# Optimization experiments

Measured on AMD Instinct MI355X. Metric: run time of the kernel, lower is better.

The kernel has to match this reference:

```python
"""One inference step of a 4-layer hybrid streaming encoder trunk (chunk-causal, CHUNK = 64).

Layer i uses token mixer (i mod 2): even layers = chunked band attention with a learned,
clipped relative-position bias (own chunk + 8 previous chunks); odd layers = Mamba-2 SSD
(grouped B/C, depthwise causal conv on x/B/C, chunked scan, SiLU gate, grouped RMSNorm).
Every layer is followed by a dense squared-ReLU MLP. Post-norm DeepNorm residuals:
x <- LayerNorm(ALPHA * x + sublayer(x)).

Inputs
  x_prompt    (BATCH, SEQ, D_MODEL)           first SEQ frames of new streams, positions 0..SEQ-1
  x_sample    (DEC_BATCH, DEC_SEQ, D_MODEL)   next frames of running streams, positions PAST_LEN..
  cache_k, cache_v (N_ATT_LAYERS, DEC_BATCH, min(WIN, PAST_LEN), N_HEADS, HEAD_DIM)
              newest K/V rows of the past still inside the 8-chunk left band
  state_ssm   (N_SSM_LAYERS, DEC_BATCH, SSM_HEADS, SSM_HEAD_DIM, D_STATE)  SSD recurrent state
  state_conv  (N_SSM_LAYERS, DEC_BATCH, CONV_WIDTH - 1, CONV_CH)          last x/B/C conv inputs
  then the weights (stacked per mixer type / per layer).

Output tuple
  y_prompt      (BATCH, SEQ, D_MODEL)
  y_sample      (DEC_BATCH, DEC_SEQ, D_MODEL)
  k_prompt      (N_ATT_LAYERS, BATCH, min(WIN, SEQ), N_HEADS, HEAD_DIM)   band K rows left by the prompt
  v_prompt      (N_ATT_LAYERS, BATCH, min(WIN, SEQ), N_HEADS, HEAD_DIM)
  ssm_prompt    (N_SSM_LAYERS, BATCH, SSM_HEADS, SSM_HEAD_DIM, D_STATE)
  conv_prompt   (N_SSM_LAYERS, BATCH, CONV_WIDTH - 1, CONV_CH)
  k_sample      (N_ATT_LAYERS, DEC_BATCH, DEC_SEQ, N_HEADS, HEAD_DIM)     new K rows of the sample frames
  v_sample      (N_ATT_LAYERS, DEC_BATCH, DEC_SEQ, N_HEADS, HEAD_DIM)
  ssm_sample    (N_SSM_LAYERS, DEC_BATCH, SSM_HEADS, SSM_HEAD_DIM, D_STATE)
  conv_sample   (N_SSM_LAYERS, DEC_BATCH, CONV_WIDTH - 1, CONV_CH)
"""
import math
import jax, jax.numpy as jnp
from jax import lax

D_MODEL = 1024
BATCH = 32
SEQ = 2048
DEPTH = 4
DEC_BATCH = 32
DEC_SEQ = 64
PAST_LEN = 4096

CHUNK = 64
N_LEFT_CHUNKS = 8
WIN = N_LEFT_CHUNKS * CHUNK
BAND = WIN + CHUNK
N_HEADS = 16
HEAD_DIM = D_MODEL // N_HEADS
REL_CLIP = 256
SSM_EXPAND = 2
D_INNER = SSM_EXPAND * D_MODEL
SSM_HEAD_DIM = 64
SSM_HEADS = D_INNER // SSM_HEAD_DIM
SSM_GROUPS = 8
HEADS_PER_GROUP = SSM_HEADS // SSM_GROUPS
D_STATE = 128
CONV_WIDTH = 4
CONV_CH = D_INNER + 2 * SSM_GROUPS * D_STATE
SSD_CHUNK = 64
D_FF = 4 * D_MODEL
N_ATT_LAYERS = (DEPTH + 1) // 2
N_SSM_LAYERS = DEPTH // 2
ALPHA = (2 * DEPTH) ** 0.25
BETA = (8 * DEPTH) ** -0.25
LN_EPS = 1e-5
RMS_EPS = 1e-5
NEG_INF = -1e30


def _layer_norm(x, g, b):
    xf = x.astype(jnp.float32)
    mu = jnp.mean(xf, axis=-1, keepdims=True)
    var = jnp.mean(jnp.square(xf - mu), axis=-1, keepdims=True)
    return ((xf - mu) * lax.rsqrt(var + LN_EPS) * g + b).astype(x.dtype)


def _band_attention(q, k, v, k_past, v_past, rel_table):
    """q,k,v: (B,T,H,Dh) new frames (first new frame is chunk-aligned);
    k_past,v_past: (B,P,H,Dh) newest P <= WIN past rows. Each query chunk attends to
    its own chunk and the 8 previous chunks, plus a per-head clipped relative bias."""
    bsz, t = q.shape[0], q.shape[1]
    p = k_past.shape[1]
    n_chunks = -(-t // CHUNK)
    pad_new = n_chunks * CHUNK - t
    qp = jnp.pad(q, ((0, 0), (0, pad_new), (0, 0), (0, 0)))
    kv_pad = ((0, 0), (WIN - p, pad_new), (0, 0), (0, 0))
    kbuf = jnp.pad(jnp.concatenate([k_past.astype(k.dtype), k], axis=1), kv_pad)
    vbuf = jnp.pad(jnp.concatenate([v_past.astype(v.dtype), v], axis=1), kv_pad)
    j = jnp.arange(BAND)
    r = jnp.arange(CHUNK)
    rel = jnp.clip(WIN + r[:, None] - j[None, :], -REL_CLIP, REL_CLIP) + REL_CLIP
    bias = rel_table[:, rel].astype(jnp.float32)
    scale = HEAD_DIM ** -0.5

    def one_chunk(c):
        start = c * CHUNK
        qc = lax.dynamic_slice_in_dim(qp, start, CHUNK, axis=1)
        kc = lax.dynamic_slice_in_dim(kbuf, start, BAND, axis=1)
        vc = lax.dynamic_slice_in_dim(vbuf, start, BAND, axis=1)
        s = jnp.einsum('bqhd,bkhd->bhqk', qc, kc).astype(jnp.float32) * scale + bias
        kidx = start + j
        valid = (kidx >= WIN - p) & (kidx < WIN + t)
        s = jnp.where(valid, s, NEG_INF)
        w = jax.nn.softmax(s, axis=-1).astype(vc.dtype)
        return jnp.einsum('bhqk,bkhd->bqhd', w, vc)

    out = lax.map(one_chunk, jnp.arange(n_chunks))
    out = jnp.moveaxis(out, 0, 1).reshape(bsz, n_chunks * CHUNK, N_HEADS, HEAD_DIM)
    return out[:, :t]


def _attention_mixer(x, k_past, v_past, w_qkv, rel_table, w_o):
    bsz, t, _ = x.shape
    qkv = (x @ w_qkv).reshape(bsz, t, 3, N_HEADS, HEAD_DIM)
    q, k, v = qkv[:, :, 0], qkv[:, :, 1], qkv[:, :, 2]
    o = _band_attention(q, k, v, k_past, v_past, rel_table)
    return (o.reshape(bsz, t, D_MODEL) @ w_o).astype(x.dtype), k, v


def _ssd_scan(xs, dt, a, bm, cm, h0):
    """Exact per-token SSD recurrence h_t = exp(dt_t a) h_{t-1} + dt_t x_t B_t^T, y_t = h_t C_t,
    evaluated in blocks of SSD_CHUNK. xs (B,T,G,R,P), dt (B,T,G,R), a (G,R),
    bm/cm (B,T,G,N), h0 (B,G,R,P,N). Zero-padded steps (dt = 0) leave the state unchanged."""
    bsz, t = xs.shape[0], xs.shape[1]
    n_chunks = -(-t // SSD_CHUNK)
    pad = n_chunks * SSD_CHUNK - t

    def to_chunks(u):
        u = jnp.pad(u, [(0, 0), (0, pad)] + [(0, 0)] * (u.ndim - 2))
        u = u.reshape((bsz, n_chunks, SSD_CHUNK) + u.shape[2:])
        return jnp.moveaxis(u, 1, 0)

    causal = jnp.tril(jnp.ones((SSD_CHUNK, SSD_CHUNK), dtype=bool))

    def step(h, inp):
        xc, dtc, bc, cc = inp
        cum = jnp.cumsum(dtc * a, axis=1)
        seg = cum[:, :, None] - cum[:, None, :]
        decay = jnp.exp(jnp.where(causal[None, :, :, None, None], seg, -jnp.inf))
        cb = jnp.einsum('btgn,bsgn->btsg', cc, bc)
        y = jnp.einsum('btsg,btsgr,bsgr,bsgrp->btgrp', cb, decay, dtc, xc)
        y = y + jnp.einsum('btgn,bgrpn->btgrp', cc, h) * jnp.exp(cum)[..., None]
        last = cum[:, -1]
        w_in = jnp.exp(last[:, None] - cum) * dtc
        h = h * jnp.exp(last)[..., None, None] + jnp.einsum('bsgn,bsgr,bsgrp->bgrpn', bc, w_in, xc)
        return h, y

    h, ys = lax.scan(step, h0, (to_chunks(xs), to_chunks(dt), to_chunks(bm), to_chunks(cm)))
    y = jnp.moveaxis(ys, 0, 1).reshape((bsz, n_chunks * SSD_CHUNK) + xs.shape[2:])[:, :t]
    return y, h


def _ssm_mixer(x, conv_state, ssm_state, w_in, conv_w, conv_b, dt_bias, a_log, d_skip, norm_w, w_out):
    bsz, t, _ = x.shape
    g, r, p, n = SSM_GROUPS, HEADS_PER_GROUP, SSM_HEAD_DIM, D_STATE
    proj = x @ w_in
    z = proj[..., :D_INNER]
    xbc = proj[..., D_INNER:D_INNER + CONV_CH]
    dt_raw = proj[..., D_INNER + CONV_CH:]
    xpad = jnp.concatenate([conv_state.astype(xbc.dtype), xbc], axis=1)
    conv = conv_b
    for kk in range(CONV_WIDTH):
        conv = conv + xpad[:, kk:kk + t] * conv_w[kk]
    new_conv = xpad[:, -(CONV_WIDTH - 1):]
    xbc = jax.nn.silu(conv)
    xs = xbc[..., :D_INNER].reshape(bsz, t, g, r, p)
    bm = xbc[..., D_INNER:D_INNER + g * n].reshape(bsz, t, g, n)
    cm = xbc[..., D_INNER + g * n:].reshape(bsz, t, g, n)
    dt = jax.nn.softplus((dt_raw + dt_bias).astype(jnp.float32)).reshape(bsz, t, g, r)
    a = -jnp.exp(a_log.astype(jnp.float32)).reshape(g, r)
    h0 = ssm_state.reshape(bsz, g, r, p, n).astype(jnp.float32)
    y, h = _ssd_scan(xs, dt, a, bm, cm, h0)
    y = y + d_skip.reshape(g, r)[..., None] * xs
    y = y.reshape(bsz, t, D_INNER) * jax.nn.silu(z.astype(jnp.float32))
    yg = y.reshape(bsz, t, g, D_INNER // g)
    yg = yg * lax.rsqrt(jnp.mean(jnp.square(yg), axis=-1, keepdims=True) + RMS_EPS)
    y = (yg.reshape(bsz, t, D_INNER) * norm_w).astype(x.dtype)
    return (y @ w_out).astype(x.dtype), new_conv, h.reshape(bsz, SSM_HEADS, SSM_HEAD_DIM, D_STATE)


def _mlp(x, w_up, w_down):
    return (jnp.square(jax.nn.relu(x @ w_up)) @ w_down).astype(x.dtype)


def setup_inputs(seed: int = 0) -> dict:
    key = jax.random.key(seed)
    ks = jax.random.split(key, 24)
    att_cache = min(WIN, PAST_LEN)

    def nrm(k, shape, s):
        return jax.random.normal(k, shape, jnp.float32) * s

    dt0 = jnp.exp(jax.random.uniform(ks[12], (N_SSM_LAYERS, SSM_HEADS), jnp.float32,
                                     math.log(1e-3), math.log(1e-1)))
    return {
        'x_prompt': nrm(ks[0], (BATCH, SEQ, D_MODEL), 1.0),
        'x_sample': nrm(ks[1], (DEC_BATCH, DEC_SEQ, D_MODEL), 1.0),
        'cache_k': nrm(ks[2], (N_ATT_LAYERS, DEC_BATCH, att_cache, N_HEADS, HEAD_DIM), 1.0),
        'cache_v': nrm(ks[3], (N_ATT_LAYERS, DEC_BATCH, att_cache, N_HEADS, HEAD_DIM), 1.0),
        'state_ssm': nrm(ks[4], (N_SSM_LAYERS, DEC_BATCH, SSM_HEADS, SSM_HEAD_DIM, D_STATE), 0.1),
        'state_conv': nrm(ks[5], (N_SSM_LAYERS, DEC_BATCH, CONV_WIDTH - 1, CONV_CH), 1.0),
        'w_qkv': nrm(ks[6], (N_ATT_LAYERS, D_MODEL, 3 * D_MODEL), D_MODEL ** -0.5),
        'rel_bias': nrm(ks[7], (N_ATT_LAYERS, N_HEADS, 2 * REL_CLIP + 1), 0.5),
        'w_attn_out': nrm(ks[8], (N_ATT_LAYERS, D_MODEL, D_MODEL), BETA * D_MODEL ** -0.5),
        'w_ssm_in': nrm(ks[9], (N_SSM_LAYERS, D_MODEL, D_INNER + CONV_CH + SSM_HEADS), D_MODEL ** -0.5),
        'conv_w': nrm(ks[10], (N_SSM_LAYERS, CONV_WIDTH, CONV_CH), CONV_WIDTH ** -0.5),
        'conv_b': nrm(ks[11], (N_SSM_LAYERS, CONV_CH), 0.02),
        'dt_bias': dt0 + jnp.log(-jnp.expm1(-dt0)),
        'a_log': jnp.log(jax.random.uniform(ks[13], (N_SSM_LAYERS, SSM_HEADS), jnp.float32, 1.0, 16.0)),
        'd_skip': 1.0 + nrm(ks[14], (N_SSM_LAYERS, SSM_HEADS), 0.1),
        'ssm_norm_w': 1.0 + nrm(ks[15], (N_SSM_LAYERS, D_INNER), 0.05),
        'w_ssm_out': nrm(ks[16], (N_SSM_LAYERS, D_INNER, D_MODEL), BETA * D_INNER ** -0.5),
        'ln_mix_g': 1.0 + nrm(ks[17], (DEPTH, D_MODEL), 0.05),
        'ln_mix_b': nrm(ks[18], (DEPTH, D_MODEL), 0.02),
        'w_ff_up': nrm(ks[19], (DEPTH, D_MODEL, D_FF), D_MODEL ** -0.5),
        'w_ff_down': nrm(ks[20], (DEPTH, D_FF, D_MODEL), BETA * D_FF ** -0.5),
        'ln_ff_g': 1.0 + nrm(ks[21], (DEPTH, D_MODEL), 0.05),
        'ln_ff_b': nrm(ks[22], (DEPTH, D_MODEL), 0.02),
    }


def reference(x_prompt, x_sample, cache_k, cache_v, state_ssm, state_conv,
              w_qkv, rel_bias, w_attn_out, w_ssm_in, conv_w, conv_b, dt_bias, a_log,
              d_skip, ssm_norm_w, w_ssm_out, ln_mix_g, ln_mix_b, w_ff_up, w_ff_down,
              ln_ff_g, ln_ff_b):
    bp = x_prompt.shape[0]
    keep = min(WIN, x_prompt.shape[1])
    xp, xs = x_prompt, x_sample
    kp_l, vp_l, ks_l, vs_l = [], [], [], []
    hp_l, cp_l, hs_l, cs_l = [], [], [], []
    for i in range(DEPTH):
        if i % 2 == 0:
            li = i // 2
            empty = jnp.zeros((bp, 0, N_HEADS, HEAD_DIM), xp.dtype)
            mp, kp, vp = _attention_mixer(xp, empty, empty, w_qkv[li], rel_bias[li], w_attn_out[li])
            ms, ksm, vsm = _attention_mixer(xs, cache_k[li], cache_v[li], w_qkv[li], rel_bias[li], w_attn_out[li])
            kp_l.append(kp[:, -keep:]); vp_l.append(vp[:, -keep:])
            ks_l.append(ksm); vs_l.append(vsm)
        else:
            li = i // 2
            args = (w_ssm_in[li], conv_w[li], conv_b[li], dt_bias[li], a_log[li], d_skip[li],
                    ssm_norm_w[li], w_ssm_out[li])
            conv0 = jnp.zeros((bp, CONV_WIDTH - 1, CONV_CH), xp.dtype)
            h00 = jnp.zeros((bp, SSM_HEADS, SSM_HEAD_DIM, D_STATE), jnp.float32)
            mp, cp, hp = _ssm_mixer(xp, conv0, h00, *args)
            ms, csm, hsm = _ssm_mixer(xs, state_conv[li], state_ssm[li], *args)
            hp_l.append(hp); cp_l.append(cp)
            hs_l.append(hsm); cs_l.append(csm)
        xp = _layer_norm(ALPHA * xp + mp, ln_mix_g[i], ln_mix_b[i])
        xs = _layer_norm(ALPHA * xs + ms, ln_mix_g[i], ln_mix_b[i])
        xp = _layer_norm(ALPHA * xp + _mlp(xp, w_ff_up[i], w_ff_down[i]), ln_ff_g[i], ln_ff_b[i])
        xs = _layer_norm(ALPHA * xs + _mlp(xs, w_ff_up[i], w_ff_down[i]), ln_ff_g[i], ln_ff_b[i])
    k_prompt = jnp.stack(kp_l)
    v_prompt = jnp.stack(vp_l)
    ssm_prompt = jnp.stack(hp_l)
    conv_prompt = jnp.stack(cp_l)
    k_sample = jnp.stack(ks_l)
    v_sample = jnp.stack(vs_l)
    ssm_sample = jnp.stack(hs_l)
    conv_sample = jnp.stack(cs_l)
    return (xp, xs, k_prompt, v_prompt, ssm_prompt, conv_prompt,
            k_sample, v_sample, ssm_sample, conv_sample)
```

## Files before the change

### kernel.hip

```cpp
#include <hip/hip_runtime.h>
#include <hip/hip_cooperative_groups.h>
#include <cstdio>
#include <cstdint>
namespace cg = cooperative_groups;
__device__ __forceinline__ int lane_id_() { return (int)__builtin_amdgcn_mbcnt_hi(~0u, __builtin_amdgcn_mbcnt_lo(~0u, 0u)); }
namespace pg8 {
#define PG8_LAS __attribute__((address_space(3)))
typedef unsigned short bf16_t;
typedef short bf16x8 __attribute__((ext_vector_type(8)));
typedef float f32x4 __attribute__((ext_vector_type(4)));
typedef unsigned u32x4 __attribute__((ext_vector_type(4)));
constexpr int BM = 256, BK = 64, HALF = 128, HTB = HALF * BK * 2  , STAGE_BYTES = 8 * HTB, NXCD = 8, WGM = 8;

__host__ __device__ __forceinline__ int lds_byte(int r, int c) { const int st = (r >> 4) * 2 + (c >> 5), rr = r & 15, cc = c & 31, ob = rr * 64 + cc * 2; return st * 1024 + (ob ^ (((ob >> 9) & 1) << 5)); }
__host__ __device__ __forceinline__ void stage_rc(int b, int& R, int& C) { const int st = b / 1024, sb = b % 1024, swz = sb ^ (((sb >> 9) & 1) << 5); R = (st >> 1) * 16 + swz / 64; C = (st & 1) * 32 + (swz % 64) / 2; }
__host__ __device__ __forceinline__ int perm32(int rho) { const int n = rho >> 4, i = rho & 15; return 8 * (i >> 2) + 4 * n + (i & 3); }

struct Unit { int pm, pn; };
struct Gemm { const bf16_t* A; const bf16_t* Bt; int M, N, K, lda; };

struct StaticOrder {
    int nM, nN, nwg, G, c;
    __host__ __device__ void init(int M, int N, int G_, int c_) { nM = M / BM; nN = N / BM; nwg = nM * nN; G = G_; c = c_; }
    __host__ __device__ bool next(int i, Unit& u) const {
        const long L = (long)i * G + c; if (L >= nwg) return false;
        int wgid = (int)L; { const int q = nwg / NXCD, r = nwg % NXCD, xcd = wgid % NXCD, off = wgid / NXCD; wgid = (xcd < r ? xcd * (q + 1) : r * (q + 1) + (xcd - r) * q) + off; }
        const int nig = WGM * nN, gid = wgid / nig, fm = gid * WGM, gsz = (nM - fm) < WGM ? (nM - fm) : WGM;
        u.pm = fm + ((wgid % nig) % gsz); u.pn = (wgid % nig) / gsz; return true;
    }
    __device__ __forceinline__ void a_ready(const Unit&) const {}
    __device__ __forceinline__ void done(const Unit&) const {}
};

__device__ __forceinline__ unsigned cvt_pk_bf16(float lo, float hi) { unsigned r; asm volatile("v_cvt_pk_bf16_f32 %0, %1, %2" : "=v"(r) : "v"(lo), "v"(hi)); return r; }
typedef float f32x2 __attribute__((ext_vector_type(2)));
template <class Epi, class Sched, bool ALIGN_EPI = false, bool SP2 = false>
__device__ __forceinline__ void gemm_phase(PG8_LAS unsigned char* lds, const Gemm g, const Sched& S, const Epi& E, const int wave_id) {
    int tid_ = wave_id * 64 + lane_id_(); asm volatile("" : "+v"(tid_));
    const int tid = tid_, wid = __builtin_amdgcn_readfirstlane(tid >> 6), lane = tid & 63, wr = wid >> 2, wc = wid & 3, fr = lane & 15, fq = lane >> 4;
    const int K = g.K, nt = K / BK;
    unsigned voffA[2], voffB[2];
#pragma unroll
    for (int i = 0; i < 2; ++i) { int R, C; stage_rc(tid * 16 + i * 8192, R, C); const int Rb = Epi::PERM ? ((R & ~31) + perm32(R & 31)) : R;
        voffA[i] = (unsigned)(R * g.lda + C) * 2u; voffB[i] = (unsigned)(Rb * K + C) * 2u; }
    const size_t kstep = (size_t)(BK * 2);
    const size_t hstepA = (size_t)HALF * g.lda * 2, hstepB = (size_t)HALF * K * 2;
    const size_t tstepA = 2 * hstepA, tstepB = 2 * hstepB;
    const unsigned ldsw = (unsigned)wid * 1024u;
    const int aoff = lds_byte(wr * 64 + fr, fq * 8), boff = lds_byte(wc * 32 + fr, fq * 8);
#define PG8_SA(b, h) (((b) * 2 + (h)) * HTB)
#define PG8_SB(b, h) ((4 + (b) * 2 + (h)) * HTB)
#define PG8_STAGE(bufoff, gbase, voff) do { _Pragma("unroll") for (int _i = 0; _i < 2; ++_i) \
        __builtin_amdgcn_global_load_lds((const unsigned*)((const char*)(gbase) + (voff)[_i]), (PG8_LAS unsigned*)(lds + (bufoff) + ldsw + _i * 8192), 16, 0, 0); } while (0)
#define PG8_LDA(dst, b, h) do { _Pragma("unroll") for (int m = 0; m < 4; ++m) _Pragma("unroll") for (int k = 0; k < 2; ++k) dst[m][k] = *(const PG8_LAS bf16x8*)(lds + PG8_SA(b, h) + aoff + m * 2048 + k * 1024); } while (0)
#define PG8_LDB(dst, b, h) do { _Pragma("unroll") for (int n = 0; n < 2; ++n) _Pragma("unroll") for (int k = 0; k < 2; ++k) dst[n][k] = *(const PG8_LAS bf16x8*)(lds + PG8_SB(b, h) + boff + n * 2048 + k * 1024); } while (0)
#define PG8_MMA(ai, bj, At, Bt) do { __builtin_amdgcn_s_setprio(1); _Pragma("unroll") for (int m = 0; m < 4; ++m) _Pragma("unroll") for (int n = 0; n < 2; ++n) _Pragma("unroll") for (int k = 0; k < 2; ++k) \
        acc[ai][bj][m][n] = __builtin_amdgcn_mfma_f32_16x16x32_bf16(Bt[n][k], At[m][k], acc[ai][bj][m][n], 0, 0, 0); __builtin_amdgcn_s_setprio(0); } while (0)
#define PG8_WAIT_V(n) asm volatile("s_waitcnt vmcnt(" #n ")" ::: "memory")
#define PG8_WAIT_L(n) asm volatile("s_waitcnt lgkmcnt(" #n ")" ::: "memory")
#define PG8_BAR __builtin_amdgcn_s_barrier()
#define PG8_SCHED __builtin_amdgcn_sched_barrier(0)
    Unit cur, nxt; int ui = 0;
    if (!S.next(0, cur)) return;
    f32x4 acc[2][2][4][2];
#pragma unroll
    for (int a = 0; a < 2; ++a)
#pragma unroll
        for (int b = 0; b < 2; ++b)
#pragma unroll
            for (int m = 0; m < 4; ++m)
#pragma unroll
                for (int n = 0; n < 2; ++n) acc[a][b][m][n] = (f32x4){0.f, 0.f, 0.f, 0.f};
    bf16x8 At[4][2], B0[2][2], B1[2][2];
    const char* cA = (const char*)g.A + (size_t)cur.pm * tstepA; const char* cB = (const char*)g.Bt + (size_t)cur.pn * tstepB;
    S.a_ready(cur);
    if constexpr (Epi::HAS_PF) E.prefetch(cur, tid);
    if constexpr (SP2) {
        PG8_STAGE(PG8_SB(0, 0), cB, voffB); PG8_STAGE(PG8_SB(0, 1), cB + hstepB, voffB); PG8_STAGE(PG8_SA(0, 0), cA, voffA); PG8_STAGE(PG8_SA(0, 1), cA + hstepA, voffA);
        if (wr == 1) PG8_BAR;
        PG8_WAIT_V(2); PG8_BAR;
        PG8_STAGE(PG8_SB(1, 0), cB + kstep, voffB); PG8_STAGE(PG8_SA(1, 0), cA + kstep, voffA); PG8_STAGE(PG8_SB(1, 1), cB + hstepB + kstep, voffB);
        PG8_WAIT_V(6); PG8_BAR;
    } else {
        PG8_STAGE(PG8_SB(0, 0), cB, voffB); PG8_STAGE(PG8_SA(0, 0), cA, voffA); PG8_STAGE(PG8_SB(0, 1), cB + hstepB, voffB); PG8_STAGE(PG8_SA(0, 1), cA + hstepA, voffA);
        if (wr == 1) PG8_BAR;
        PG8_WAIT_V(4); PG8_BAR;
        PG8_STAGE(PG8_SB(1, 0), cB + kstep, voffB); PG8_STAGE(PG8_SA(1, 0), cA + kstep, voffA); PG8_STAGE(PG8_SB(1, 1), cB + hstepB + kstep, voffB);
        PG8_WAIT_V(6); PG8_BAR;
    }
    for (;;) {
        const bool has_next = S.next(ui + 1, nxt);
        const char* nA = has_next ? (const char*)g.A + (size_t)nxt.pm * tstepA : cA; const char* nB = has_next ? (const char*)g.Bt + (size_t)nxt.pn * tstepB : cB;
        for (int t = 0; t < nt; t += 2) {
            const bool last = (t == nt - 2);
            if constexpr (Epi::HAS_WARM) { if (t == nt - 8) E.warm(cur, wid, lane, lds + 141312); }
            const char* a1 = cA + (size_t)(t + 1) * kstep;
            const char* a2 = last ? nA : cA + (size_t)(t + 2) * kstep; const char* b2 = last ? nB : cB + (size_t)(t + 2) * kstep;
            const char* a3 = a2 + kstep; const char* b3 = b2 + kstep;
            if (last && has_next) S.a_ready(nxt);
            if constexpr (SP2) {
            PG8_LDB(B0, 0, 0); PG8_LDB(B1, 0, 1); PG8_SCHED; PG8_LDA(At, 0, 0); PG8_STAGE(PG8_SA(1, 1), a1 + hstepA, voffA);
            PG8_WAIT_V(8); PG8_WAIT_L(0); PG8_BAR; PG8_MMA(0, 0, At, B0); PG8_MMA(0, 1, At, B1); PG8_BAR; PG8_SCHED;
            PG8_LDA(At, 0, 1); PG8_STAGE(PG8_SB(0, 0), b2, voffB); PG8_STAGE(PG8_SB(0, 1), b2 + hstepB, voffB); PG8_STAGE(PG8_SA(0, 0), a2, voffA);
            PG8_WAIT_V(8); PG8_WAIT_L(0); PG8_BAR; PG8_MMA(1, 0, At, B0); PG8_MMA(1, 1, At, B1); PG8_BAR; PG8_SCHED;
            PG8_LDB(B0, 1, 0); PG8_LDB(B1, 1, 1); PG8_SCHED; PG8_LDA(At, 1, 0); PG8_STAGE(PG8_SA(0, 1), a2 + hstepA, voffA);
            PG8_WAIT_V(8); PG8_WAIT_L(0); PG8_BAR; PG8_MMA(0, 0, At, B0); PG8_MMA(0, 1, At, B1); PG8_BAR; PG8_SCHED;
            PG8_LDA(At, 1, 1); PG8_STAGE(PG8_SB(1, 0), b3, voffB); PG8_STAGE(PG8_SB(1, 1), b3 + hstepB, voffB); PG8_STAGE(PG8_SA(1, 0), a3, voffA);
            PG8_WAIT_V(8); PG8_WAIT_L(0); PG8_BAR; PG8_MMA(1, 0, At, B0); PG8_MMA(1, 1, At, B1); PG8_BAR; PG8_SCHED;
            } else {
            PG8_LDB(B0, 0, 0); PG8_SCHED; PG8_LDA(At, 0, 0); PG8_STAGE(PG8_SA(1, 1), a1 + hstepA, voffA);
            PG8_WAIT_L(8); PG8_BAR; PG8_WAIT_L(0); PG8_MMA(0, 0, At, B0); PG8_BAR; PG8_SCHED;
            PG8_LDB(B1, 0, 1); PG8_STAGE(PG8_SB(0, 0), b2, voffB);
            PG8_BAR; PG8_WAIT_L(0); PG8_MMA(0, 1, At, B1); PG8_BAR;
            PG8_LDA(At, 0, 1); PG8_STAGE(PG8_SA(0, 0), a2, voffA);
            PG8_BAR; PG8_WAIT_L(0); PG8_MMA(1, 0, At, B0); PG8_BAR; PG8_SCHED;
            PG8_STAGE(PG8_SB(0, 1), b2 + hstepB, voffB);
            PG8_WAIT_V(6); PG8_BAR; PG8_MMA(1, 1, At, B1); PG8_BAR;
            PG8_LDB(B0, 1, 0); PG8_SCHED; PG8_LDA(At, 1, 0); PG8_STAGE(PG8_SA(0, 1), a2 + hstepA, voffA);
            PG8_WAIT_L(8); PG8_BAR; PG8_WAIT_L(0); PG8_MMA(0, 0, At, B0); PG8_BAR; PG8_SCHED;
            PG8_LDB(B1, 1, 1); PG8_STAGE(PG8_SB(1, 0), b3, voffB);
            PG8_BAR; PG8_WAIT_L(0); PG8_MMA(0, 1, At, B1); PG8_BAR;
            PG8_LDA(At, 1, 1); PG8_STAGE(PG8_SA(1, 0), a3, voffA);
            PG8_BAR; PG8_WAIT_L(0); PG8_MMA(1, 0, At, B0); PG8_BAR; PG8_SCHED;
            PG8_STAGE(PG8_SB(1, 1), b3 + hstepB, voffB);
            PG8_WAIT_V(6); PG8_BAR; PG8_MMA(1, 1, At, B1); PG8_BAR;
            }
        }
        if constexpr (ALIGN_EPI) { if (wr == 0) PG8_BAR; }
        if constexpr (!Epi::AFTER_DRAIN) { E(acc, cur, wr, wc, fr, fq); S.done(cur); }
        if (!has_next) break;
#pragma unroll
        for (int a = 0; a < 2; ++a)
#pragma unroll
            for (int b = 0; b < 2; ++b)
#pragma unroll
                for (int m = 0; m < 4; ++m)
#pragma unroll
                    for (int n = 0; n < 2; ++n) acc[a][b][m][n] = (f32x4){0.f, 0.f, 0.f, 0.f};
        cur = nxt; cA = nA; cB = nB; ++ui;
        if constexpr (Epi::HAS_PF) E.prefetch(cur, tid);
        if constexpr (ALIGN_EPI) { if (wr == 1) PG8_BAR; }
    }
    PG8_WAIT_V(0);
    if constexpr (!ALIGN_EPI) { if (wr == 0) PG8_BAR; }
    PG8_BAR;
    if constexpr (Epi::AFTER_DRAIN) { E.fused(acc, cur, wr, wc, fr, fq, lds, wid, lane); S.done(cur); }
#undef PG8_SA
#undef PG8_SB
#undef PG8_STAGE
#undef PG8_LDA
#undef PG8_LDB
#undef PG8_MMA
#undef PG8_WAIT_V
#undef PG8_WAIT_L
#undef PG8_BAR
#undef PG8_SCHED
}
}
#define LAS __attribute__((address_space(3)))
typedef unsigned short bf16;
typedef float f32x4 __attribute__((ext_vector_type(4)));
typedef float f32x16 __attribute__((ext_vector_type(16)));
typedef short bf16x8 __attribute__((ext_vector_type(8)));
typedef short s16x4 __attribute__((ext_vector_type(4)));
typedef unsigned u32x4 __attribute__((ext_vector_type(4)));
typedef unsigned u32x2 __attribute__((ext_vector_type(2)));
typedef float f32x2_t __attribute__((ext_vector_type(2)));
typedef __bf16 bf16x2_t __attribute__((ext_vector_type(2)));

constexpr int D = 1024, MP = 65536, MS = 2048, M = MP + MS, DFF = 4096;
constexpr int LDP = 6144, NPROJ = 6176, NPROJ_PAD = 6400;
constexpr float ALPHA = 1.6817928305074290f, LN_EPS = 1e-5f, RMS_EPS = 1e-5f, LOG2E = 1.4426950408889634f;
constexpr size_t O_KP = 69206016, O_VP = 102760448, O_HP = 136314880, O_CP = 153092096, O_KS = 153878528, O_VS = 158072832, O_HS = 162267136, O_CS = 179044352;
constexpr size_t MiB = 1u << 20;
constexpr size_t WS_WA = 1 * MiB, WS_WB = 14 * MiB, WS_WUP = 18 * MiB, WS_WDN = 26 * MiB, WS_XB = 34 * MiB, WS_DT = 166 * MiB, WS_BIG = 175 * MiB;
constexpr size_t WS_O = WS_BIG + 396 * MiB, WS_CK = WS_BIG + 528 * MiB, WS_CV = WS_BIG + 560 * MiB, WS_END = WS_BIG + 792 * MiB;
constexpr size_t WS_AUX = WS_END, WS_ST0 = WS_AUX, WS_ST1 = WS_AUX + 2304 * 1024, WS_CSA = WS_AUX + 4608 * 1024, WS_BWA = WS_CSA + 32 * 1024, WS_CSU = WS_CSA + 64 * 1024, WS_BWU = WS_CSA + 80 * 1024, WS_MR0 = WS_AUX + 4736 * 1024, WS_MR1 = WS_AUX + 5312 * 1024, WS_WDN1 = WS_AUX + 6 * MiB, WS_END2 = WS_AUX + 14 * MiB;
constexpr float FXS = 1048576.f, FXI = 1.f / 1048576.f;
typedef long long i64x2_t __attribute__((ext_vector_type(2)));
constexpr int LDS_BYTES = 147456;

__device__ __forceinline__ unsigned pk2(float lo, float hi) { f32x2_t v = {lo, hi}; bf16x2_t b = __builtin_convertvector(v, bf16x2_t); return __builtin_bit_cast(unsigned, b); }
__device__ __forceinline__ float bf2f(unsigned short u) { return __uint_as_float((unsigned)u << 16); }
__device__ __forceinline__ float bflo(unsigned u) { return __uint_as_float(u << 16); }
__device__ __forceinline__ float bfhi(unsigned u) { return __uint_as_float(u & 0xffff0000u); }
__device__ __forceinline__ float fexp2(float x) { return __builtin_amdgcn_exp2f(x); }
__device__ __forceinline__ float frcp(float x) { return __builtin_amdgcn_rcpf(x); }
__device__ __forceinline__ float silu_f(float v) { return v * frcp(1.0f + fexp2(-v * LOG2E)); }
__device__ __forceinline__ int crow(int r, int hi) { return (r & 3) + 8 * (r >> 2) + 4 * hi; }
__device__ __forceinline__ bf16x8 pack8(const f32x16& x, int s) {
    u32x4 p; p.x = pk2(x[8 * s], x[8 * s + 1]); p.y = pk2(x[8 * s + 2], x[8 * s + 3]); p.z = pk2(x[8 * s + 4], x[8 * s + 5]); p.w = pk2(x[8 * s + 6], x[8 * s + 7]);
    return __builtin_bit_cast(bf16x8, p);
}
#define MFMA32(a, b, c) __builtin_amdgcn_mfma_f32_32x32x16_bf16((a), (b), (c), 0, 0, 0)
__device__ __forceinline__ float wave_sum(float v) {
#pragma unroll
    for (int o = 1; o < 64; o <<= 1) v += __shfl_xor(v, o);
    return v;
}

namespace pg8 {
struct RowNorm {
    const float* st; const float* cs; const float* bw; float* mr_out;
    PG8_LAS float* T;
    float mu[2][4], rs[2][4]; f32x4 c[2][2], b[2][2];
    __device__ __forceinline__ void load(const Unit& u, int wr, int wc, int fr, int fq, const f32x4 pfa, const f32x4 pfb) {
        if (!st) return;
        const int tid = (wr * 4 + wc) * 64 + fq * 16 + fr;
        if (tid < 256) { const float mean = ((pfa[0] + pfa[2]) + (pfb[0] + pfb[2])) * (1.f / 1024.f), var = ((pfa[1] + pfa[3]) + (pfb[1] + pfb[3])) * (1.f / 1024.f) - mean * mean;
            const f32x2_t mrv = {mean, 1.0f / sqrtf(var + LN_EPS)};
            *(PG8_LAS f32x2_t*)(T + 2 * tid) = mrv;
            if (mr_out && u.pn == 0) *(f32x2_t*)(mr_out + 2 * (unsigned)(u.pm * BM + tid)) = mrv; }
        PG8_LAS float* CB = T + 1024;
        if (tid >= 256 && tid < 320) { const int t4 = 4 * (tid - 256); const f32x4 cc = *(const f32x4*)(cs + u.pn * BM + t4), bb = *(const f32x4*)(bw + u.pn * BM + t4);
            *(PG8_LAS f32x4*)(CB + t4) = cc; *(PG8_LAS f32x4*)(CB + 256 + t4) = bb; }
        asm volatile("s_waitcnt lgkmcnt(0)" ::: "memory"); __builtin_amdgcn_s_barrier(); asm volatile("" ::: "memory");
        const int cl = wc * 32 + 8 * fq;
#pragma unroll
        for (int bj = 0; bj < 2; ++bj)
#pragma unroll
            for (int n = 0; n < 2; ++n) { c[bj][n] = *(const PG8_LAS f32x4*)(CB + cl + bj * HALF + 4 * n); b[bj][n] = *(const PG8_LAS f32x4*)(CB + 256 + cl + bj * HALF + 4 * n); }
#pragma unroll
        for (int ai = 0; ai < 2; ++ai)
#pragma unroll
            for (int m = 0; m < 4; ++m) { const f32x2_t v = *(const PG8_LAS f32x2_t*)(T + 2 * (ai * HALF + wr * 64 + m * 16 + fr)); mu[ai][m] = v.x; rs[ai][m] = v.y; }
    }
    __device__ __forceinline__ f32x4 apply(const f32x4 a, int ai, int m, int bj, int n) const { return st ? (a - c[bj][n] * mu[ai][m]) * rs[ai][m] + b[bj][n] : a; }
};
#define PG8_PF_MEMBERS mutable f32x4 pfa, pfb; static constexpr bool HAS_PF = true, HAS_WARM = false; \
    __device__ __forceinline__ void prefetch(const Unit& u, int tid) const { if (st && tid < 256) { const float* sp = st + 8 * (unsigned)(u.pm * BM + tid); pfa = *(const f32x4*)sp; pfb = *(const f32x4*)(sp + 4); } }
struct EpiQKV {
    static constexpr bool PERM = true, AFTER_DRAIN = false;
    bf16_t* QKV; float* out; int li; const float* st; const float* cs; const float* bw; float* mr_out; PG8_LAS float* T; PG8_PF_MEMBERS
    __device__ __forceinline__ void operator()(const f32x4 (&acc)[2][2][4][2], const Unit& u, int wr, int wc, int fr, int fq) const {
        asm volatile("" : "+v"(fr));
        RowNorm rn; rn.st = st; rn.cs = cs; rn.bw = bw; rn.mr_out = mr_out; rn.T = T; rn.load(u, wr, wc, fr, fq, pfa, pfb);
        float* fdst = nullptr;
        if (u.pn >= 4) {
            const bool isv = u.pn >= 8;
            if (u.pm < 256) { const int b = u.pm >> 3, tt = u.pm & 7; if (tt >= 6) fdst = out + (isv ? O_VP : O_KP) + ((size_t)(li * 32 + b) * 512 + (size_t)(tt - 6) * 256) * 1024; }
            else fdst = out + (isv ? O_VS : O_KS) + ((size_t)li * 2048 + (size_t)(u.pm - 256) * 256) * 1024;
        }
        const int col0 = u.pn * BM + wc * 32 + 8 * fq, colk = (u.pn & 3) * BM + wc * 32 + 8 * fq;
#pragma unroll
        for (int ai = 0; ai < 2; ++ai)
#pragma unroll
            for (int m = 0; m < 4; ++m) { const int rl = ai * HALF + wr * 64 + m * 16 + fr; bf16_t* rowp = QKV + (unsigned)((u.pm * BM + rl) * 3072 + col0);
#pragma unroll
                for (int bj = 0; bj < 2; ++bj) { const f32x4 v0 = rn.apply(acc[ai][bj][m][0], ai, m, bj, 0), v1 = rn.apply(acc[ai][bj][m][1], ai, m, bj, 1);
                    u32x4 w; w.x = pk2(v0[0], v0[1]); w.y = pk2(v0[2], v0[3]); w.z = pk2(v1[0], v1[1]); w.w = pk2(v1[2], v1[3]);
                    *(u32x4*)(rowp + bj * HALF) = w;
                    if (fdst) { float* fp = fdst + (unsigned)(rl * 1024 + colk + bj * HALF); *(f32x4*)fp = v0; *(f32x4*)(fp + 4) = v1; } }
                asm volatile("" ::: "memory"); }
    }
};
struct EpiBf16Plain {
    static constexpr bool PERM = true, AFTER_DRAIN = false;
    bf16_t* O; int ldc; int relu2; const float* st; const float* cs; const float* bw; float* mr_out; PG8_LAS float* T; PG8_PF_MEMBERS
    __device__ __forceinline__ void operator()(const f32x4 (&acc)[2][2][4][2], const Unit& u, int wr, int wc, int fr, int fq) const {
        asm volatile("" : "+v"(fr));
        RowNorm rn; rn.st = st; rn.cs = cs; rn.bw = bw; rn.mr_out = mr_out; rn.T = T; rn.load(u, wr, wc, fr, fq, pfa, pfb);
        const int col0 = u.pn * BM + wc * 32 + 8 * fq;
#pragma unroll
        for (int ai = 0; ai < 2; ++ai)
#pragma unroll
            for (int m = 0; m < 4; ++m) { const int rl = ai * HALF + wr * 64 + m * 16 + fr; bf16_t* rowp = O + (unsigned)((u.pm * BM + rl) * ldc + col0);
#pragma unroll
                for (int bj = 0; bj < 2; ++bj) { f32x4 v0 = rn.apply(acc[ai][bj][m][0], ai, m, bj, 0), v1 = rn.apply(acc[ai][bj][m][1], ai, m, bj, 1);
                    if (relu2) { v0 = __builtin_elementwise_max(v0, (f32x4){0.f, 0.f, 0.f, 0.f}); v1 = __builtin_elementwise_max(v1, (f32x4){0.f, 0.f, 0.f, 0.f}); v0 = v0 * v0; v1 = v1 * v1; }
                    u32x4 w; w.x = pk2(v0[0], v0[1]); w.y = pk2(v0[2], v0[3]); w.z = pk2(v1[0], v1[1]); w.w = pk2(v1[2], v1[3]);
                    *(u32x4*)(rowp + bj * HALF) = w; } }
    }
};
struct EpiSsmIn {
    static constexpr bool PERM = true, AFTER_DRAIN = false;
    bf16_t* P; float* DT; const float* st; const float* cs; const float* bw; float* mr_out; PG8_LAS float* T; PG8_PF_MEMBERS
    __device__ __forceinline__ void operator()(const f32x4 (&acc)[2][2][4][2], const Unit& u, int wr, int wc, int fr, int fq) const {
        asm volatile("" : "+v"(fr));
        RowNorm rn; rn.st = st; rn.cs = cs; rn.bw = bw; rn.mr_out = mr_out; rn.T = T; rn.load(u, wr, wc, fr, fq, pfa, pfb);
        if (u.pn < 24) {
            const int col0 = u.pn * BM + wc * 32 + 8 * fq;
#pragma unroll
            for (int ai = 0; ai < 2; ++ai)
#pragma unroll
                for (int m = 0; m < 4; ++m) { const int rl = ai * HALF + wr * 64 + m * 16 + fr; bf16_t* rowp = P + (unsigned)((u.pm * BM + rl) * LDP + col0);
#pragma unroll
                    for (int bj = 0; bj < 2; ++bj) { const f32x4 v0 = rn.apply(acc[ai][bj][m][0], ai, m, bj, 0), v1 = rn.apply(acc[ai][bj][m][1], ai, m, bj, 1);
                        u32x4 w; w.x = pk2(v0[0], v0[1]); w.y = pk2(v0[2], v0[3]); w.z = pk2(v1[0], v1[1]); w.w = pk2(v1[2], v1[3]);
                        *(u32x4*)(rowp + bj * HALF) = w; }
                    asm volatile("" ::: "memory"); }
        } else if (wc == 0) {
#pragma unroll
            for (int ai = 0; ai < 2; ++ai)
#pragma unroll
                for (int m = 0; m < 4; ++m) { const int rl = ai * HALF + wr * 64 + m * 16 + fr; float* fp = DT + (unsigned)((u.pm * BM + rl) * 32 + 8 * fq);
                    *(f32x4*)fp = rn.apply(acc[ai][0][m][0], ai, m, 0, 0); *(f32x4*)(fp + 4) = rn.apply(acc[ai][0][m][1], ai, m, 0, 1); }
        }
    }
};
struct EpiResid {
    static constexpr bool PERM = true, AFTER_DRAIN = false, HAS_PF = false, HAS_WARM = false;
    __device__ __forceinline__ void warm(const Unit& u, int wid, int lane, PG8_LAS unsigned char* dummy) const {
#pragma unroll
        for (int i = 0; i < 2; ++i) { const int line = wid * 128 + i * 64 + lane, row = line >> 2, seg = line & 3;
            const char* gp = (const char*)XB + ((size_t)(unsigned)((u.pm * BM + row) * D + u.pn * BM)) * 2 + seg * 128;
            __builtin_amdgcn_global_load_lds((const unsigned*)gp, (PG8_LAS unsigned*)(dummy + wid * 256), 4, 0, 0); }
    }
    bf16_t* XB; const float* st_in; const float* gin; const float* bin; float* st_out; PG8_LAS float* P;
    static constexpr int DEPTH = 1;
    __device__ __forceinline__ void operator()(const f32x4 (&acc)[2][2][4][2], const Unit& u, int wr, int wc, int fr, int fq) const {
        asm volatile("" : "+v"(fr));
        const int col0 = u.pn * BM + wc * 32 + 8 * fq;
        const unsigned rowb0 = (unsigned)(u.pm * BM + wr * 64 + fr);
        PG8_LAS float* GB = P + 3072;
        { const int tid_ = (wr * 4 + wc) * 64 + fq * 16 + fr;
          if (st_in && tid_ < 64) { const f32x4 gg = *(const f32x4*)(gin + u.pn * BM + 4 * tid_), bb = *(const f32x4*)(bin + u.pn * BM + 4 * tid_);
              *(PG8_LAS f32x4*)(GB + 4 * tid_) = gg; *(PG8_LAS f32x4*)(GB + 256 + 4 * tid_) = bb; } }
        if (st_in) { asm volatile("s_waitcnt lgkmcnt(0)" ::: "memory"); __builtin_amdgcn_s_barrier(); asm volatile("" ::: "memory"); }
        const int cl = wc * 32 + 8 * fq;
#pragma unroll
        for (int ai = 0; ai < 2; ++ai) {
            u32x4 xv[4][2]; f32x2_t mr[4];
#pragma unroll
            for (int m = 0; m < 4; ++m) { const unsigned row_ = rowb0 + (unsigned)(ai * HALF + m * 16); const bf16_t* rp_ = XB + row_ * D + col0;
                xv[m][0] = *(const u32x4*)rp_; xv[m][1] = *(const u32x4*)(rp_ + HALF);
                if (st_in) mr[m] = *(const f32x2_t*)(st_in + 2 * row_); else mr[m] = (f32x2_t){0.f, 1.f}; }
            asm volatile("" ::: "memory");
#pragma unroll
            for (int m = 0; m < 4; ++m) {
                const unsigned row = rowb0 + (unsigned)(ai * HALF + m * 16);
                bf16_t* rowb = XB + row * D + col0;
                float mean = 0.f, rstd = 1.f;
                if (st_in) { mean = mr[m].x; rstd = mr[m].y; }
                float s1 = 0.f, s2 = 0.f;
#pragma unroll
                for (int bj = 0; bj < 2; ++bj) {
                    const u32x4 xw = xv[m][bj];
                    f32x4 x0 = (f32x4){bflo(xw.x), bfhi(xw.x), bflo(xw.y), bfhi(xw.y)}, x1 = (f32x4){bflo(xw.z), bfhi(xw.z), bflo(xw.w), bfhi(xw.w)};
                    if (st_in) { int c_ = cl + bj * HALF; asm volatile("" : "+v"(c_));
                        const f32x4 g0 = *(const PG8_LAS f32x4*)(GB + c_), g1 = *(const PG8_LAS f32x4*)(GB + c_ + 4), b0 = *(const PG8_LAS f32x4*)(GB + 256 + c_), b1 = *(const PG8_LAS f32x4*)(GB + 256 + c_ + 4);
                        x0 = (x0 - mean) * rstd * g0 + b0; x1 = (x1 - mean) * rstd * g1 + b1; }
                    const f32x4 v0 = x0 * ALPHA + acc[ai][bj][m][0], v1 = x1 * ALPHA + acc[ai][bj][m][1];
                    u32x4 w; w.x = pk2(v0[0], v0[1]); w.y = pk2(v0[2], v0[3]); w.z = pk2(v1[0], v1[1]); w.w = pk2(v1[2], v1[3]); *(u32x4*)(rowb + bj * HALF) = w;
                    s1 += ((v0[0] + v0[1]) + (v0[2] + v0[3])) + ((v1[0] + v1[1]) + (v1[2] + v1[3]));
                    s2 += ((v0[0] * v0[0] + v0[1] * v0[1]) + (v0[2] * v0[2] + v0[3] * v0[3])) + ((v1[0] * v1[0] + v1[1] * v1[1]) + (v1[2] * v1[2] + v1[3] * v1[3])); }
                s1 += __shfl_xor(s1, 16); s2 += __shfl_xor(s2, 16); s1 += __shfl_xor(s1, 32); s2 += __shfl_xor(s2, 32);
                if (fq == 0) *(PG8_LAS f32x2_t*)(P + ((ai * HALF + wr * 64 + m * 16 + fr) * 4 + wc) * 2) = (f32x2_t){s1, s2};
            }
            asm volatile("" ::: "memory");
        }
        asm volatile("s_waitcnt lgkmcnt(0)" ::: "memory"); __builtin_amdgcn_s_barrier(); asm volatile("" ::: "memory");
        const int tid = (wr * 4 + wc) * 64 + fq * 16 + fr;
        if (tid < 256) { const f32x4 qa = *(const PG8_LAS f32x4*)(P + tid * 8), qb = *(const PG8_LAS f32x4*)(P + tid * 8 + 4);
            *(f32x2_t*)(st_out + 8 * (unsigned)(u.pm * BM + tid) + 2 * u.pn) = (f32x2_t){(qa[0] + qa[2]) + (qb[0] + qb[2]), (qa[1] + qa[3]) + (qb[1] + qb[3])}; }
    }
};
}
#define XB_TMO      128
#define XB_XCNT(j)  (256  + 64 * (j))
#define XB_XSUB(j)  (1280 + 64 * (j))
#define XB_XGEN(j)  (2304 + 64 * (j))
#define XB_TOP      3328
#define XB_TOPGEN   3392
#define XCD_BAR_WORDS 3456
#define XB_SPIN_CAP (1u << 18)

__device__ __forceinline__ unsigned xb_ld(unsigned* p)              { return __hip_atomic_load(p, __ATOMIC_RELAXED, __HIP_MEMORY_SCOPE_AGENT); }
__device__ __forceinline__ unsigned xb_add(unsigned* p, unsigned v) { return __hip_atomic_fetch_add(p, v, __ATOMIC_RELAXED, __HIP_MEMORY_SCOPE_AGENT); }
__device__ __forceinline__ unsigned xb_xcc_id() { return (unsigned)__builtin_amdgcn_s_getreg((3 << 11) | 20) & 0xFu; }
#define XB_SPIN(cond, bar) do { unsigned _sp = 0; while (cond) { __builtin_amdgcn_s_sleep(1); \
    if ((++_sp & 255u) == 0u) { if (xb_ld(&(bar)[XB_TMO])) break; if (_sp > XB_SPIN_CAP) { atomicAdd(&(bar)[XB_TMO], 1u); break; } } } } while (0)

struct XcdBarrier {
    int w0;
    unsigned* bar; unsigned x;
    volatile LAS unsigned* st;
};

__device__ __forceinline__ XcdBarrier xcd_barrier_post(unsigned* bar, volatile LAS unsigned* st) {
    XcdBarrier b; b.bar = bar; b.x = xb_xcc_id(); b.st = st;
    if (threadIdx.x == 0) (void)xb_add(&bar[XB_XCNT(b.x)], 1u);
    return b;
}
__device__ __forceinline__ void xcd_barrier_complete(unsigned* bar, unsigned x, unsigned& nloc, unsigned& nx) {
    const unsigned G = gridDim.x * gridDim.y * gridDim.z;
    unsigned sum, cnt, mine, sp = 0u;
    for (;;) {
        sum = 0u; cnt = 0u; mine = 0u;
#pragma unroll
        for (unsigned j = 0; j < 16; ++j) { const unsigned c = xb_ld(&bar[XB_XCNT(j)]); sum += c; cnt += (c > 0u) ? 1u : 0u; mine = (j == x) ? c : mine; }
        if (sum == G) break;
        __builtin_amdgcn_s_sleep(1);
        if ((++sp & 255u) == 0u) { if (xb_ld(&bar[XB_TMO])) break; if (sp > XB_SPIN_CAP) { atomicAdd(&bar[XB_TMO], 1u); break; } }
    }
    nloc = mine > 0u ? mine : 1u; nx = cnt > 0u ? cnt : 1u;
}

__device__ __forceinline__ void xcd_barrier(const XcdBarrier& b) {
    asm volatile("s_waitcnt vmcnt(0)" ::: "memory");
    __syncthreads();
    if (b.w0 == 0 && lane_id_() == 0) {
        unsigned* bar = b.bar;
        __builtin_amdgcn_s_waitcnt(0);
        unsigned nloc = b.st[0], nx = b.st[1];
        if (nloc == 0u) { xcd_barrier_complete(bar, b.x, nloc, nx); b.st[0] = nloc; b.st[1] = nx; }
        const unsigned old = xb_add(&bar[XB_XSUB(b.x)], 1u);
        const unsigned gen = old / nloc;
        if (old + 1u == (gen + 1u) * nloc) {
            __builtin_amdgcn_fence(__ATOMIC_RELEASE, "agent");
            asm volatile("s_waitcnt vmcnt(0)" ::: "memory");
            const unsigned og = xb_add(&bar[XB_TOP], 1u);
            const unsigned tg = og / nx;
            if (og + 1u == (tg + 1u) * nx) xb_add(&bar[XB_TOPGEN], 1u);
            else XB_SPIN(xb_ld(&bar[XB_TOPGEN]) == tg, bar);
            __builtin_amdgcn_fence(__ATOMIC_ACQUIRE, "agent");
            xb_add(&bar[XB_XGEN(b.x)], 1u);
            asm volatile("s_waitcnt vmcnt(0)" ::: "memory");
        } else {
            XB_SPIN(xb_ld(&bar[XB_XGEN(b.x)]) == gen, bar);
            __builtin_amdgcn_fence(__ATOMIC_ACQUIRE, "agent");
            asm volatile("s_waitcnt vmcnt(0)" ::: "memory");
        }
    }
    __syncthreads();
}

struct Args { const float* in[25]; int ph_lo, ph_hi; };
#define AIN(k) (a.in[(k) + z])
struct Frame { unsigned char* lds; int tid, lane, wave, G, bid; };

__device__ __forceinline__ void transpose_item(const float* W, int K, int N, bf16* WT, float* scr, int item, int lane) {
    const int nblk = N / 32, kb = item / nblk, nb = item % nblk, k0 = 64 * kb, n0 = 32 * nb;
#pragma unroll 8
    for (int i = 0; i < 32; ++i) { const int kk = 2 * i + (lane >> 5); scr[kk * 33 + (lane & 31)] = W[(size_t)(k0 + kk) * N + n0 + (lane & 31)]; }
    asm volatile("s_waitcnt lgkmcnt(0)" ::: "memory");
    const int c = lane & 7;
#pragma unroll
    for (int j = 0; j < 4; ++j) { const int n = (lane >> 3) + 8 * j; const float* s = scr + (8 * c) * 33 + n;
        u32x4 o; o.x = pk2(s[0 * 33], s[1 * 33]); o.y = pk2(s[2 * 33], s[3 * 33]); o.z = pk2(s[4 * 33], s[5 * 33]); o.w = pk2(s[6 * 33], s[7 * 33]);
        *(u32x4*)(WT + (size_t)(n0 + n) * K + k0 + 8 * c) = o; }
    asm volatile("s_waitcnt lgkmcnt(0)" ::: "memory");
}
__device__ __forceinline__ void transpose_fold_item(const float* W, int K, int N, bf16* WT, const float* g, const float* b, float* cs, float* bw, float* scr, int nb, int lane) {
    const int n0 = 32 * nb; float csp = 0.f, bwp = 0.f;
    for (int k0 = 0; k0 < K; k0 += 64) {
#pragma unroll 8
        for (int i = 0; i < 32; ++i) { const int kk = 2 * i + (lane >> 5); const float w = W[(size_t)(k0 + kk) * N + n0 + (lane & 31)];
            const float wg = w * g[k0 + kk]; const float wr = bflo(pk2(wg, 0.f) & 0xffffu); scr[kk * 33 + (lane & 31)] = wr; csp += wr; bwp += w * b[k0 + kk]; }
        asm volatile("s_waitcnt lgkmcnt(0)" ::: "memory");
        const int c = lane & 7;
#pragma unroll
        for (int j = 0; j < 4; ++j) { const int n = (lane >> 3) + 8 * j; const float* s = scr + (8 * c) * 33 + n;
            u32x4 o; o.x = pk2(s[0 * 33], s[1 * 33]); o.y = pk2(s[2 * 33], s[3 * 33]); o.z = pk2(s[4 * 33], s[5 * 33]); o.w = pk2(s[6 * 33], s[7 * 33]);
            *(u32x4*)(WT + (size_t)(n0 + n) * K + k0 + 8 * c) = o; }
        asm volatile("s_waitcnt lgkmcnt(0)" ::: "memory");
    }
    csp += __shfl_xor(csp, 32); bwp += __shfl_xor(bwp, 32);
    if (lane < 32) { cs[n0 + lane] = csp; bw[n0 + lane] = bwp; }
}
__device__ __forceinline__ void cvt_stream(const float* src, bf16* dst, size_t n, size_t gtid, size_t gthreads) {
    for (size_t i = gtid * 8; i < n; i += gthreads * 8) { const f32x4 a = *(const f32x4*)(src + i), b = *(const f32x4*)(src + i + 4);
        u32x4 o; o.x = pk2(a[0], a[1]); o.y = pk2(a[2], a[3]); o.z = pk2(b[0], b[1]); o.w = pk2(b[2], b[3]); *(u32x4*)(dst + i) = o; }
}
__device__ __forceinline__ void convert_phase(const Frame& F, const Args& a, int z, int L) {
    unsigned char* ws = (unsigned char*)AIN(24); float* outp = (float*)AIN(23); const int li = L >> 1; const bool ssm = (L & 1);
    float* scr = (float*)(F.lds + F.wave * 16384);
    const int gw = F.bid * 8 + F.wave, NGW = F.G * 8;
    const float* Wa = ssm ? AIN(9) + (size_t)li * D * NPROJ : AIN(6) + (size_t)li * D * 3072; const int Na = ssm ? NPROJ : 3072;
    const float* Wb = ssm ? AIN(16) + (size_t)li * 2048 * D : AIN(8) + (size_t)li * D * D; const int Kb = ssm ? 2048 : D;
    const float* Wu = AIN(19) + (size_t)L * D * DFF; const float* Wd = AIN(20) + (size_t)L * DFF * D;
    const bool foldA = (L > 0);
    const float* gA = AIN(21) + (L - 1) * D; const float* bA = AIN(22) + (L - 1) * D;
    const float* gU = AIN(17) + L * D; const float* bU = AIN(18) + L * D;
    const int Ia = foldA ? Na / 32 : (D / 64) * (Na / 32), Ib = (Kb / 64) * (D / 32), Iu = DFF / 32, Id = (DFF / 64) * (D / 32);
    const int NIT = Ia + Ib + Iu + Id;
    for (int it = gw; it < NIT; it += NGW) {
        int r = it;
        if (r < Iu) { transpose_fold_item(Wu, D, DFF, (bf16*)(ws + WS_WUP), gU, bU, (float*)(ws + WS_CSU), (float*)(ws + WS_BWU), scr, r, F.lane); continue; } r -= Iu;
        if (r < Ia) { if (foldA) transpose_fold_item(Wa, D, Na, (bf16*)(ws + WS_WA), gA, bA, (float*)(ws + WS_CSA), (float*)(ws + WS_BWA), scr, r, F.lane);
                      else transpose_item(Wa, D, Na, (bf16*)(ws + WS_WA), scr, r, F.lane); continue; } r -= Ia;
        if (r < Ib) { transpose_item(Wb, Kb, D, (bf16*)(ws + WS_WB), scr, r, F.lane); continue; } r -= Ib;
        transpose_item(Wd, DFF, D, (bf16*)(ws + WS_WDN), scr, r, F.lane);
    }
    const size_t gtid = (size_t)F.bid * 512 + F.tid, gth = (size_t)F.G * 512;
    if (!ssm) {
        cvt_stream(AIN(2) + (size_t)li * 32 * 512 * 1024, (bf16*)(ws + WS_CK), (size_t)32 * 512 * 1024, gtid, gth);
        cvt_stream(AIN(3) + (size_t)li * 32 * 512 * 1024, (bf16*)(ws + WS_CV), (size_t)32 * 512 * 1024, gtid, gth);
    }
    if (L == 0) {
        const size_t n = (size_t)M * D, np = (size_t)MP * D;
        bf16* XB = (bf16*)(ws + WS_XB);
        for (size_t i = gtid * 8; i < n; i += gth * 8) { const float* src = i < np ? AIN(0) + i : AIN(1) + (i - np);
            const f32x4 x0 = *(const f32x4*)src, x1 = *(const f32x4*)(src + 4);
            u32x4 o; o.x = pk2(x0[0], x0[1]); o.y = pk2(x0[2], x0[3]); o.z = pk2(x1[0], x1[1]); o.w = pk2(x1[2], x1[3]); *(u32x4*)(XB + i) = o; }
    }
}
__device__ __forceinline__ void ln_phase(const Frame& F, float* X, const bf16* XB, const float* g, const float* b) {
    const int gw = F.bid * 8 + F.wave, NGW = F.G * 8;
    f32x4 gv[4], bv[4];
#pragma unroll
    for (int j = 0; j < 4; ++j) { gv[j] = *(const f32x4*)(g + 4 * F.lane + 256 * j); bv[j] = *(const f32x4*)(b + 4 * F.lane + 256 * j); }
    for (int m = gw; m < M; m += NGW) {
        f32x4* xr = (f32x4*)(X + (size_t)m * D) + F.lane;
        const u32x2* xb = (const u32x2*)(XB + (size_t)m * D) + F.lane;
        f32x4 v[4]; float s = 0.f;
#pragma unroll
        for (int j = 0; j < 4; ++j) { const u32x2 w = xb[64 * j]; v[j] = (f32x4){bflo(w.x), bfhi(w.x), bflo(w.y), bfhi(w.y)}; s += (v[j][0] + v[j][1]) + (v[j][2] + v[j][3]); }
        const float mean = wave_sum(s) * (1.f / D); float s2 = 0.f;
#pragma unroll
        for (int j = 0; j < 4; ++j) { v[j] = v[j] - mean; s2 += (v[j][0] * v[j][0] + v[j][1] * v[j][1]) + (v[j][2] * v[j][2] + v[j][3] * v[j][3]); }
        const float rstd = 1.f / sqrtf(wave_sum(s2) * (1.f / D) + LN_EPS);
#pragma unroll
        for (int j = 0; j < 4; ++j) xr[64 * j] = v[j] * rstd * gv[j] + bv[j];
    }
}

__device__ __forceinline__ void attn_phase(const Frame& F, const float* relb, const bf16* QKV, const bf16* CK, const bf16* CV, bf16* O) {
    float* tbl = (float*)F.lds;
    for (int i = F.tid; i < 16 * 513; i += 512) tbl[i] = relb[i] * LOG2E;
    __syncthreads();
    LAS unsigned char* const vtl = (LAS unsigned char*)F.lds + 32896 + F.wave * 9216;
    LAS unsigned char* const qtl = (LAS unsigned char*)F.lds + 106624 + F.wave * 4608;
    const int lane = F.lane, l31 = lane & 31, hh = lane >> 5;
    const int i16 = lane & 15, q4 = i16 >> 2, p4 = i16 & 3, dblk = (lane >> 4) & 1;
    const int gw = F.bid * 8 + F.wave, NGW = F.G * 8;
    constexpr int NITEM = (32 * 32 + 32) * 32;
    constexpr float C2 = 0.125f * LOG2E;
    const int xw = (F.bid >> 3) * 8 + F.wave, xn = (F.G >> 3) * 8, xcd = F.bid & 7;
    for (int jt = xw; jt < NITEM / 8; jt += xn) {
        int lq_ = lane; asm volatile("" : "+v"(lq_));
        LAS unsigned char* const wbase = vtl + (((lq_ >> 3) * 72 + 8 * (lq_ & 7)) * 2);
        LAS unsigned char* const fbase = vtl + (((lq_ & 31) * 72 + 8 * (lq_ >> 5)) * 2);
        LAS unsigned char* const qbase = qtl + (((lq_ & 31) * 72 + 8 * (lq_ >> 5)) * 2);
        LAS unsigned char* const tbase = vtl + (((4 * (lq_ >> 5) + ((lq_ & 15) >> 2)) * 72 + 16 * ((lq_ >> 4) & 1) + 4 * (lq_ & 3)) * 2);
        const bool smp = jt >= 4096; const int r0 = smp ? jt - 4096 : jt;
        const int r = smp ? r0 : (r0 & ~255) | ((r0 + 10 * (r0 >> 8)) & 255);
        const int qh = r & 1, c = smp ? 0 : (r >> 1) & 31, h = smp ? (r >> 1) & 15 : (r >> 6) & 15, b = xcd + 8 * (smp ? (r >> 5) : (r >> 10));
        const size_t qrow0 = smp ? (size_t)MP + b * 64 + 32 * qh : (size_t)b * 2048 + 64 * c + 32 * qh;
        { bf16x8 qr[4];
#pragma unroll
          for (int i = 0; i < 4; ++i) qr[i] = *(const bf16x8*)(QKV + (qrow0 + 8 * i + (lane >> 3)) * 3072 + h * 64 + 8 * (lane & 7));
#pragma unroll
          for (int i = 0; i < 4; ++i) *(LAS bf16x8*)(qtl + ((8 * i + (lane >> 3)) * 72 + 8 * (lane & 7)) * 2) = qr[i]; }
        asm volatile("" ::: "memory");
        f32x16 o0, o1;
#pragma unroll
        for (int i = 0; i < 16; ++i) { o0[i] = 0.f; o1[i] = 0.f; }
        float mrun = -1e30f, lsum = 0.f;
        const float* tb = tbl + h * 513;
        const int jb0 = smp ? 0 : (c >= 8 ? 0 : 8 - c);
        bf16x8 kr[8], vr[8];
        { const bf16 *K0, *V0; int p0;
          if (!smp) { K0 = QKV + ((size_t)b * 2048 + 64 * (c - 8 + jb0)) * 3072 + 1024 + h * 64; V0 = K0 + 1024; p0 = 3072; }
          else { K0 = CK + ((size_t)b * 512) * 1024 + h * 64; V0 = CV + ((size_t)b * 512) * 1024 + h * 64; p0 = 1024; }
          const unsigned vo_ = ((unsigned)(lane >> 3) * (unsigned)p0 + 8u * (unsigned)(lane & 7)) * 2u;
#pragma unroll
          for (int i = 0; i < 8; ++i) { const unsigned o_ = vo_ + (unsigned)i * 16u * (unsigned)p0; kr[i] = *(const bf16x8*)((const char*)K0 + o_); vr[i] = *(const bf16x8*)((const char*)V0 + o_); } }
        for (int jb = jb0; jb <= 8; ++jb) {
            const bf16 *Kp, *Vp; int pitch;
            if (!smp) { Kp = QKV + ((size_t)b * 2048 + 64 * (c - 8 + jb)) * 3072 + 1024 + h * 64; Vp = Kp + 1024; pitch = 3072; }
            else if (jb < 8) { Kp = CK + ((size_t)b * 512 + 64 * jb) * 1024 + h * 64; Vp = CV + ((size_t)b * 512 + 64 * jb) * 1024 + h * 64; pitch = 1024; }
            else { Kp = QKV + ((size_t)MP + b * 64) * 3072 + 1024 + h * 64; Vp = Kp + 1024; pitch = 3072; }
            bf16x8 kf[2][4];
            asm volatile("" ::: "memory");
#pragma unroll
            for (int i = 0; i < 8; ++i) *(LAS bf16x8*)(wbase + i * 1152) = kr[i];
            asm volatile("" ::: "memory");
#pragma unroll
            for (int rb = 0; rb < 2; ++rb)
#pragma unroll
                for (int ks = 0; ks < 4; ++ks) kf[rb][ks] = *(const LAS bf16x8*)(fbase + rb * 4608 + ks * 32);
            asm volatile("" ::: "memory");
#pragma unroll
            for (int i = 0; i < 8; ++i) *(LAS bf16x8*)(wbase + i * 1152) = vr[i];
            asm volatile("" ::: "memory");
            if (jb < 8) { const bf16 *Kn, *Vn; int pn_;
                if (!smp) { Kn = Kp + (size_t)64 * 3072; Vn = Vp + (size_t)64 * 3072; pn_ = 3072; }
                else if (jb < 7) { Kn = Kp + (size_t)64 * 1024; Vn = Vp + (size_t)64 * 1024; pn_ = 1024; }
                else { Kn = QKV + ((size_t)MP + b * 64) * 3072 + 1024 + h * 64; Vn = Kn + 1024; pn_ = 3072; }
                const unsigned vo_ = ((unsigned)(lane >> 3) * (unsigned)pn_ + 8u * (unsigned)(lane & 7)) * 2u;
#pragma unroll
                for (int i = 0; i < 8; ++i) { const unsigned o_ = vo_ + (unsigned)i * 16u * (unsigned)pn_; kr[i] = *(const bf16x8*)((const char*)Kn + o_); vr[i] = *(const bf16x8*)((const char*)Vn + o_); } }
            f32x16 s0, s1;
#pragma unroll
            for (int i = 0; i < 16; ++i) { s0[i] = 0.f; s1[i] = 0.f; }
#pragma unroll
            for (int ks = 0; ks < 4; ++ks) { const bf16x8 qf = *(const LAS bf16x8*)(qbase + ks * 32); s0 = MFMA32(kf[0][ks], qf, s0); s1 = MFMA32(kf[1][ks], qf, s1); }
            if (jb <= 3) {
                const float cbias = tb[512];
#pragma unroll
                for (int i = 0; i < 16; ++i) { s0[i] = s0[i] * C2 + cbias; s1[i] = s1[i] * C2 + cbias; }
            } else if (jb == 4) {
                const int dbase = 64 * (8 - jb) + 32 * qh + l31 + 256;
#pragma unroll
                for (int i = 0; i < 16; ++i) { const int k0 = crow(i, hh); int i0 = dbase - k0; i0 = i0 > 512 ? 512 : i0; s0[i] = s0[i] * C2 + tb[i0]; }
                asm volatile("" ::: "memory");
#pragma unroll
                for (int i = 0; i < 16; ++i) { const int k0 = crow(i, hh); int i1 = dbase - k0 - 32; i1 = i1 > 512 ? 512 : i1; s1[i] = s1[i] * C2 + tb[i1]; }
            } else {
                const float* pb = tb + (64 * (8 - jb) + 32 * qh + l31 + 256 - 4 * hh - 59);
#pragma unroll
                for (int i = 0; i < 16; ++i) { const int ci = (i & 3) + 8 * (i >> 2); s0[i] = s0[i] * C2 + pb[59 - ci]; }
                asm volatile("" ::: "memory");
#pragma unroll
                for (int i = 0; i < 16; ++i) { const int ci = (i & 3) + 8 * (i >> 2); s1[i] = s1[i] * C2 + pb[27 - ci]; }
            }
            float mx = s0[0];
#pragma unroll
            for (int i = 1; i < 16; ++i) mx = fmaxf(mx, s0[i]);
#pragma unroll
            for (int i = 0; i < 16; ++i) mx = fmaxf(mx, s1[i]);
            mx = fmaxf(mx, __shfl_xor(mx, 32));
            const float mnew = fmaxf(mrun, mx), alpha = fexp2(mrun - mnew);
            mrun = mnew;
            float ps = 0.f;
#pragma unroll
            for (int i = 0; i < 16; ++i) { s0[i] = fexp2(s0[i] - mnew); s1[i] = fexp2(s1[i] - mnew); ps += s0[i] + s1[i]; }
            lsum = lsum * alpha + ps;
#pragma unroll
            for (int i = 0; i < 16; ++i) { o0[i] *= alpha; o1[i] *= alpha; }
#pragma unroll
            for (int rb = 0; rb < 2; ++rb)
#pragma unroll
                for (int s2 = 0; s2 < 2; ++s2) {
                    const bf16x8 pf = pack8(rb ? s1 : s0, s2);
#pragma unroll
                    for (int db = 0; db < 2; ++db) {
                        const s16x4 lo = __builtin_amdgcn_ds_read_tr16_b64_v4i16((LAS s16x4*)(tbase + (32 * rb + 16 * s2) * 144 + db * 64));
                        const s16x4 hi = __builtin_amdgcn_ds_read_tr16_b64_v4i16((LAS s16x4*)(tbase + (32 * rb + 16 * s2 + 8) * 144 + db * 64));
                        const bf16x8 va = __builtin_shufflevector(lo, hi, 0, 1, 2, 3, 4, 5, 6, 7);
                        if (db == 0) o0 = MFMA32(va, pf, o0); else o1 = MFMA32(va, pf, o1);
                    }
                }
            asm volatile("" ::: "memory");
        }
        const float inv = 1.0f / (lsum + __shfl_xor(lsum, 32));
        bf16* orow = O + (qrow0 + l31) * D + h * 64 + 4 * hh;
#pragma unroll
        for (int i4 = 0; i4 < 4; ++i4) {
            u32x2 w0; w0.x = pk2(o0[4 * i4] * inv, o0[4 * i4 + 1] * inv); w0.y = pk2(o0[4 * i4 + 2] * inv, o0[4 * i4 + 3] * inv); *(u32x2*)(orow + 8 * i4) = w0;
            u32x2 w1; w1.x = pk2(o1[4 * i4] * inv, o1[4 * i4 + 1] * inv); w1.y = pk2(o1[4 * i4 + 2] * inv, o1[4 * i4 + 3] * inv); *(u32x2*)(orow + 32 + 8 * i4) = w1;
        }
    }
}
constexpr int SX_XT = 0, SX_XWT = 36864, SX_BT = 73728, SX_BS = 92160, SX_CS = 109568, SX_DT = 126976, SX_CUM = SX_DT + 1024, SX_WIN = SX_DT + 2048, SX_PART = SX_DT + 3072;
__device__ __forceinline__ void ssd_phase(const Frame& F, const Args& a, int z, int li, bf16* PROJ, const float* DT, bf16* dryXB) {
    float* outp = (float*)AIN(23);
    unsigned char* lds = F.lds;
    bf16* Xt = (bf16*)(lds + SX_XT); bf16* Xwt = (bf16*)(lds + SX_XWT); bf16* Bt = (bf16*)(lds + SX_BT); bf16* Bs = (bf16*)(lds + SX_BS); bf16* Cs = (bf16*)(lds + SX_CS);
    float* dts = (float*)(lds + SX_DT); float* cums = (float*)(lds + SX_CUM); float* wins = (float*)(lds + SX_WIN); float* part = (float*)(lds + SX_PART);
    const int tid = F.tid, lane = F.lane, wave = F.wave, l31 = lane & 31, hh = lane >> 5;
    const int r = wave >> 1, half = wave & 1;
    const float* conv_w = AIN(10) + (size_t)li * 4 * 4096; const float* conv_b = AIN(11) + (size_t)li * 4096;
    const float* dt_bias = AIN(12) + li * 32; const float* a_log = AIN(13) + li * 32; const float* d_skip = AIN(14) + li * 32; const float* norm_w = AIN(15) + (size_t)li * 2048;
    for (int item = F.bid; item < 512; item += F.G) {
        const bool smp = item >= 256; const int bg = item & 255, b = bg >> 3, g = bg & 7;
        const size_t row0 = smp ? (size_t)MP + b * 64 : (size_t)b * 2048; const int nchunks = smp ? 1 : 32;
        const int hglob = g * 4 + r;
        const float Dr = d_skip[hglob];
        f32x16 hT[4];
        const size_t hoff = (((size_t)(li * 32 + b) * 32 + hglob) * 64 + 32 * half + l31) * 128 + 4 * hh;
        if (smp) { const float* hs = AIN(4) + hoff;
#pragma unroll
            for (int nb = 0; nb < 4; ++nb)
#pragma unroll
                for (int i4 = 0; i4 < 4; ++i4) { const f32x4 v = *(const f32x4*)(hs + 32 * nb + 8 * i4); hT[nb][4 * i4] = v[0]; hT[nb][4 * i4 + 1] = v[1]; hT[nb][4 * i4 + 2] = v[2]; hT[nb][4 * i4 + 3] = v[3]; }
        } else {
#pragma unroll
            for (int nb = 0; nb < 4; ++nb)
#pragma unroll
                for (int i = 0; i < 16; ++i) hT[nb][i] = 0.f;
        }
        float dt_pf = (tid < 256) ? DT[(row0 + lane) * 32 + g * 4 + wave] : 0.f;
#pragma unroll 1
        for (int c = 0; c < nchunks; ++c) {
            const size_t rowc = row0 + 64 * c;
            int lane_ = F.lane; asm volatile("" : "+v"(lane_));
            const int lane = lane_, l31 = lane & 31, hh = lane >> 5, tid = wave * 64 + lane;
            const int role = lane < 32 ? 0 : (lane < 48 ? 1 : 2);
            const int chbase = role == 0 ? g * 256 + 8 * lane : (role == 1 ? 2048 + g * 128 + 8 * (lane - 32) : 3072 + g * 128 + 8 * (lane - 48));
            if (tid < 256) {
                const int hr = g * 4 + wave;
                const float raw = dt_pf + dt_bias[hr];
                if (c + 1 < nchunks) dt_pf = DT[(rowc + 64 + lane) * 32 + hr];
                const float dt = raw > 20.f ? raw : log1pf(__expf(raw));
                const float am = -__expf(a_log[hr]) * LOG2E;
                float v = dt * am;
#pragma unroll
                for (int o = 1; o < 64; o <<= 1) { const float n = __shfl_up(v, o); if (lane >= o) v += n; }
                const float last = __shfl(v, 63);
                dts[wave * 64 + lane] = dt; cums[wave * 64 + lane] = v; wins[wave * 64 + lane] = fexp2(last - v) * dt;
            }
            __syncthreads();
            {
                const bf16* src = PROJ + 2048 + chbase;
                u32x4 raw[11];
#pragma unroll
                for (int i = 0; i < 11; ++i) {
                    const int rr = 8 * wave - 3 + i;
                    if (rr >= 0 || c > 0) raw[i] = *(const u32x4*)(src + (size_t)((long)rowc + rr) * LDP);
                    else if (!smp) raw[i] = (u32x4){0u, 0u, 0u, 0u};
                    else { const float* sc = AIN(5) + ((size_t)(li * 32 + b) * 3 + (3 + rr)) * 4096 + chbase; const f32x4 s0 = *(const f32x4*)sc, s1 = *(const f32x4*)(sc + 4);
                        raw[i] = (u32x4){pk2(s0[0], s0[1]), pk2(s0[2], s0[3]), pk2(s1[0], s1[1]), pk2(s1[2], s1[3])}; }
                }
                if (c == nchunks - 1 && wave == 7) {
                    float* co = outp + (smp ? O_CS : O_CP) + ((size_t)(li * 32 + b) * 3) * 4096 + chbase;
#pragma unroll
                    for (int k = 0; k < 3; ++k) { const u32x4 rw = raw[8 + k];
                        *(f32x4*)(co + k * 4096) = (f32x4){bflo(rw.x), bfhi(rw.x), bflo(rw.y), bfhi(rw.y)}; *(f32x4*)(co + k * 4096 + 4) = (f32x4){bflo(rw.z), bfhi(rw.z), bflo(rw.w), bfhi(rw.w)}; }
                }
                float win8[8];
                { const float* wp = wins + (lane < 32 ? (lane >> 3) : 0) * 64 + 8 * wave;
                  const f32x4 wa = *(const f32x4*)wp, wb = *(const f32x4*)(wp + 4);
                  win8[0] = wa[0]; win8[1] = wa[1]; win8[2] = wa[2]; win8[3] = wa[3]; win8[4] = wb[0]; win8[5] = wb[1]; win8[6] = wb[2]; win8[7] = wb[3]; }
#pragma unroll
                for (int hb = 0; hb < 2; ++hb) {
                    f32x4 wv[4], bvv;
#pragma unroll
                    for (int k = 0; k < 4; ++k) wv[k] = *(const f32x4*)(conv_w + k * 4096 + chbase + 4 * hb);
                    bvv = *(const f32x4*)(conv_b + chbase + 4 * hb);
                    unsigned pc[4][4];
#pragma unroll
                    for (int e4 = 0; e4 < 4; ++e4) {
                        const int e = 4 * hb + e4;
                        float xv[11];
#pragma unroll
                        for (int i = 0; i < 11; ++i) { const unsigned wd = raw[i][e >> 1]; xv[i] = (e & 1) ? bfhi(wd) : bflo(wd); }
                        const float w0 = wv[0][e4], w1 = wv[1][e4], w2 = wv[2][e4], w3 = wv[3][e4], bb = bvv[e4];
                        float o[8];
#pragma unroll
                        for (int j = 0; j < 8; ++j) o[j] = silu_f(bb + w0 * xv[j] + w1 * xv[j + 1] + w2 * xv[j + 2] + w3 * xv[j + 3]);
#pragma unroll
                        for (int j2 = 0; j2 < 4; ++j2) pc[e4][j2] = pk2(o[2 * j2], o[2 * j2 + 1]);
                        if (role == 0) {
                            *(u32x4*)(Xt + (8 * lane + e) * 72 + 8 * (wave ^ (lane & 7))) = (u32x4){pc[e4][0], pc[e4][1], pc[e4][2], pc[e4][3]};
                            *(u32x4*)(Xwt + (8 * lane + e) * 72 + 8 * (wave ^ (lane & 7))) = (u32x4){pk2(o[0] * win8[0], o[1] * win8[1]), pk2(o[2] * win8[2], o[3] * win8[3]), pk2(o[4] * win8[4], o[5] * win8[5]), pk2(o[6] * win8[6], o[7] * win8[7])};
                        } else if (role == 1) {
                            *(u32x4*)(Bt + (8 * (lane - 32) + e) * 72 + 8 * (wave ^ (lane & 7))) = (u32x4){pc[e4][0], pc[e4][1], pc[e4][2], pc[e4][3]};
                        }
                    }
                    if (role != 0) {
                        bf16* dst = (role == 1 ? Bs + 8 * (lane - 32) : Cs + 8 * (lane - 48)) + (8 * wave) * 136 + 4 * hb;
#pragma unroll
                        for (int j2 = 0; j2 < 4; ++j2) {
                            u32x2 lo, hi;
                            lo.x = __builtin_amdgcn_perm(pc[1][j2], pc[0][j2], 0x05040100u); hi.x = __builtin_amdgcn_perm(pc[1][j2], pc[0][j2], 0x07060302u);
                            lo.y = __builtin_amdgcn_perm(pc[3][j2], pc[2][j2], 0x05040100u); hi.y = __builtin_amdgcn_perm(pc[3][j2], pc[2][j2], 0x07060302u);
                            *(u32x2*)(dst + (2 * j2) * 136) = lo; *(u32x2*)(dst + (2 * j2 + 1) * 136) = hi;
                        }
                    }
                }
            }
            __syncthreads();
            bf16* zr0 = PROJ + (rowc + l31) * LDP + g * 256 + 64 * r + 32 * half + 4 * hh; bf16* zr1 = zr0 + (size_t)32 * LDP;
            u32x2 zp0[4], zp1[4];
#pragma unroll
            for (int i4 = 0; i4 < 4; ++i4) { zp0[i4] = *(const u32x2*)(zr0 + 8 * i4); zp1[i4] = *(const u32x2*)(zr1 + 8 * i4); }
            f32x16 cb00, cb01, cb11;
#pragma unroll
            for (int i = 0; i < 16; ++i) { cb00[i] = 0.f; cb01[i] = 0.f; cb11[i] = 0.f; }
#pragma unroll
            for (int ns = 0; ns < 8; ++ns) {
                const bf16x8 a0 = *(const bf16x8*)(Bs + l31 * 136 + 16 * ns + 8 * hh), a1 = *(const bf16x8*)(Bs + (32 + l31) * 136 + 16 * ns + 8 * hh);
                const bf16x8 c0 = *(const bf16x8*)(Cs + l31 * 136 + 16 * ns + 8 * hh), c1 = *(const bf16x8*)(Cs + (32 + l31) * 136 + 16 * ns + 8 * hh);
                cb00 = MFMA32(a0, c0, cb00); cb01 = MFMA32(a0, c1, cb01); cb11 = MFMA32(a1, c1, cb11);
            }
            const float* cumr = cums + r * 64; const float* dtr = dts + r * 64;
            const float cum_t0 = cumr[l31], cum_t1 = cumr[32 + l31];
#pragma unroll
            for (int i4 = 0; i4 < 4; ++i4) {
                const f32x4 cs0 = *(const f32x4*)(cumr + 8 * i4 + 4 * hh), cs1 = *(const f32x4*)(cumr + 32 + 8 * i4 + 4 * hh);
                const f32x4 ds0 = *(const f32x4*)(dtr + 8 * i4 + 4 * hh), ds1 = *(const f32x4*)(dtr + 32 + 8 * i4 + 4 * hh);
#pragma unroll
                for (int j = 0; j < 4; ++j) { const int i = 4 * i4 + j, s = 8 * i4 + 4 * hh + j;
                    float v00 = cb00[i] * fexp2(fminf(cum_t0 - cs0[j], 0.f)) * ds0[j]; v00 = (s <= l31) ? v00 : 0.f; v00 += (s == l31) ? Dr : 0.f; cb00[i] = v00;
                    cb01[i] = cb01[i] * fexp2(fminf(cum_t1 - cs0[j], 0.f)) * ds0[j];
                    float v11 = cb11[i] * fexp2(fminf(cum_t1 - cs1[j], 0.f)) * ds1[j]; v11 = (s <= l31) ? v11 : 0.f; v11 += (s == l31) ? Dr : 0.f; cb11[i] = v11; }
            }
            f32x16 y0, y1;
#pragma unroll
            for (int i = 0; i < 16; ++i) { y0[i] = 0.f; y1[i] = 0.f; }
#pragma unroll
            for (int nb = 0; nb < 4; ++nb)
#pragma unroll
                for (int s2 = 0; s2 < 2; ++s2) {
                    const bf16x8 ha = pack8(hT[nb], s2);
                    const int n0 = 32 * nb + 16 * s2 + 4 * hh;
                    const s16x4 c0l = *(const s16x4*)(Cs + l31 * 136 + n0), c0h = *(const s16x4*)(Cs + l31 * 136 + n0 + 8);
                    const s16x4 c1l = *(const s16x4*)(Cs + (32 + l31) * 136 + n0), c1h = *(const s16x4*)(Cs + (32 + l31) * 136 + n0 + 8);
                    y0 = MFMA32(ha, __builtin_shufflevector(c0l, c0h, 0, 1, 2, 3, 4, 5, 6, 7), y0);
                    y1 = MFMA32(ha, __builtin_shufflevector(c1l, c1h, 0, 1, 2, 3, 4, 5, 6, 7), y1);
                }
            { const float e0 = fexp2(cum_t0), e1 = fexp2(cum_t1);
#pragma unroll
              for (int i = 0; i < 16; ++i) { y0[i] *= e0; y1[i] *= e1; } }
            { const bf16* xrow = Xt + (64 * r + 32 * half + l31) * 72;
#pragma unroll
              for (int s2 = 0; s2 < 2; ++s2) {
                  const int swx = 8 * ((4 * half + (l31 >> 3)) & 7);
                  const s16x4 x0l = *(const s16x4*)(xrow + ((16 * s2) ^ swx) + 4 * hh), x0h = *(const s16x4*)(xrow + ((16 * s2 + 8) ^ swx) + 4 * hh);
                  const s16x4 x1l = *(const s16x4*)(xrow + ((32 + 16 * s2) ^ swx) + 4 * hh), x1h = *(const s16x4*)(xrow + ((32 + 16 * s2 + 8) ^ swx) + 4 * hh);
                  const bf16x8 xa0 = __builtin_shufflevector(x0l, x0h, 0, 1, 2, 3, 4, 5, 6, 7), xa1 = __builtin_shufflevector(x1l, x1h, 0, 1, 2, 3, 4, 5, 6, 7);
                  y0 = MFMA32(xa0, pack8(cb00, s2), y0);
                  y1 = MFMA32(xa0, pack8(cb01, s2), y1);
                  y1 = MFMA32(xa1, pack8(cb11, s2), y1);
              } }
            {
                float ss0 = 0.f, ss1 = 0.f;
#pragma unroll
                for (int i4 = 0; i4 < 4; ++i4) {
                    const u32x2 z0 = zp0[i4], z1 = zp1[i4];
                    const float za[4] = {bflo(z0.x), bfhi(z0.x), bflo(z0.y), bfhi(z0.y)}, zb[4] = {bflo(z1.x), bfhi(z1.x), bflo(z1.y), bfhi(z1.y)};
#pragma unroll
                    for (int j = 0; j < 4; ++j) { const float v0 = y0[4 * i4 + j] * silu_f(za[j]), v1 = y1[4 * i4 + j] * silu_f(zb[j]); y0[4 * i4 + j] = v0; y1[4 * i4 + j] = v1; ss0 += v0 * v0; ss1 += v1 * v1; }
                }
                ss0 += __shfl_xor(ss0, 32); ss1 += __shfl_xor(ss1, 32);
                if (hh == 0) { part[l31 * 8 + wave] = ss0; part[(32 + l31) * 8 + wave] = ss1; }
                __syncthreads();
                const f32x4 pa = *(const f32x4*)(part + l31 * 8), pb = *(const f32x4*)(part + l31 * 8 + 4), pc = *(const f32x4*)(part + (32 + l31) * 8), pd = *(const f32x4*)(part + (32 + l31) * 8 + 4);
                const float t0 = ((pa[0] + pa[1]) + (pa[2] + pa[3])) + ((pb[0] + pb[1]) + (pb[2] + pb[3])), t1 = ((pc[0] + pc[1]) + (pc[2] + pc[3])) + ((pd[0] + pd[1]) + (pd[2] + pd[3]));
                const float r0 = 1.0f / sqrtf(t0 * (1.f / 256.f) + RMS_EPS), r1 = 1.0f / sqrtf(t1 * (1.f / 256.f) + RMS_EPS);
                const float* nwp = norm_w + g * 256 + 64 * r + 32 * half + 4 * hh;
#pragma unroll
                for (int i4 = 0; i4 < 4; ++i4) { const f32x4 nw = *(const f32x4*)(nwp + 8 * i4);
                    u32x2 w0; w0.x = pk2(y0[4 * i4] * r0 * nw[0], y0[4 * i4 + 1] * r0 * nw[1]); w0.y = pk2(y0[4 * i4 + 2] * r0 * nw[2], y0[4 * i4 + 3] * r0 * nw[3]); if (!dryXB) *(u32x2*)(zr0 + 8 * i4) = w0; else if (g < 4) *(u32x2*)(dryXB + (rowc + l31) * 1024 + g * 256 + 64 * r + 32 * half + 4 * hh + 8 * i4) = w0;
                    u32x2 w1; w1.x = pk2(y1[4 * i4] * r1 * nw[0], y1[4 * i4 + 1] * r1 * nw[1]); w1.y = pk2(y1[4 * i4 + 2] * r1 * nw[2], y1[4 * i4 + 3] * r1 * nw[3]); if (!dryXB) *(u32x2*)(zr1 + 8 * i4) = w1; else if (g < 4) *(u32x2*)(dryXB + (rowc + 32 + l31) * 1024 + g * 256 + 64 * r + 32 * half + 4 * hh + 8 * i4) = w1; }
            }
            { const float dec = fexp2(cumr[63]);
#pragma unroll
              for (int nb = 0; nb < 4; ++nb)
#pragma unroll
                  for (int i = 0; i < 16; ++i) hT[nb][i] *= dec;
              const bf16* xw = Xwt + (64 * r + 32 * half + l31) * 72; const int swx = 8 * ((4 * half + (l31 >> 3)) & 7), swn = 8 * (l31 >> 3);
#pragma unroll
              for (int ss = 0; ss < 4; ++ss) { const bf16x8 bx = *(const bf16x8*)(xw + ((16 * ss + 8 * hh) ^ swx));
#pragma unroll
                  for (int nb = 0; nb < 4; ++nb) { const bf16x8 af = *(const bf16x8*)(Bt + (32 * nb + l31) * 72 + ((16 * ss + 8 * hh) ^ swn ^ (32 * (nb & 1)))); hT[nb] = MFMA32(af, bx, hT[nb]); } }
            }
            __syncthreads();
        }
        { float* ho = outp + (smp ? O_HS : O_HP) + hoff;
#pragma unroll
          for (int nb = 0; nb < 4; ++nb)
#pragma unroll
              for (int i4 = 0; i4 < 4; ++i4) *(f32x4*)(ho + 32 * nb + 8 * i4) = (f32x4){hT[nb][4 * i4], hT[nb][4 * i4 + 1], hT[nb][4 * i4 + 2], hT[nb][4 * i4 + 3]};
          }
    }
}
__global__ void __launch_bounds__(512, 2) fwd_megakernel(Args a) {
    extern __shared__ __attribute__((aligned(16))) unsigned char lds[];
    cg::grid_group grid = cg::this_grid();
    const int wv0 = __builtin_amdgcn_readfirstlane((int)threadIdx.x >> 6);
    Frame F; F.lds = lds; F.tid = threadIdx.x; F.lane = F.tid & 63; F.wave = __builtin_amdgcn_readfirstlane(F.tid >> 6); F.G = gridDim.x; F.bid = blockIdx.x;
    PG8_LAS unsigned char* glds = (PG8_LAS unsigned char*)lds;
    {
        int z = 0; asm volatile("" : "+s"(z));
        unsigned* bw = (unsigned*)AIN(24);
        if (blockIdx.x == 0) for (int i = threadIdx.x; i < XCD_BAR_WORDS; i += 512) __hip_atomic_store(bw + i, 0u, __ATOMIC_RELAXED, __HIP_MEMORY_SCOPE_AGENT);
        volatile LAS unsigned* st = (volatile LAS unsigned*)(glds + (LDS_BYTES - 16));
        if (threadIdx.x < 2) st[threadIdx.x] = 0u;
        __syncthreads();
        grid.sync();
        (void)xcd_barrier_post(bw, st);
    }
#ifndef REP_IN
#define REP_IN 1
#endif
#ifndef REP_ATT
#define REP_ATT 1
#endif
#ifndef REP_UP
#define REP_UP 1
#endif
#ifndef REP_CONV
#define REP_CONV 1
#endif
#ifndef REP_SYNC
#define REP_SYNC 1
#endif
    for (int ph = a.ph_lo; ph < a.ph_hi; ++ph) {
      const int sub_ = ph & 7; if (sub_ == 4 || (sub_ == 7 && ph != 31)) continue;
      {
        { int t_ = wv0 * 64 + lane_id_(); asm volatile("" : "+v"(t_)); F.tid = t_; F.lane = t_ & 63; F.wave = wv0; }
        { int g_ = (int)gridDim.x, b_ = (int)blockIdx.x; asm volatile("" : "+s"(g_), "+s"(b_)); F.G = g_; F.bid = b_; }
        int z = 0; asm volatile("" : "+s"(z));
        unsigned char* ws = (unsigned char*)AIN(24);
        bf16* WA = (bf16*)(ws + WS_WA); bf16* WB = (bf16*)(ws + WS_WB); bf16* WUP = (bf16*)(ws + WS_WUP); bf16* WDN = (bf16*)(ws + WS_WDN);
        bf16* XB = (bf16*)(ws + WS_XB); float* DT = (float*)(ws + WS_DT); bf16* BIG = (bf16*)(ws + WS_BIG);
        bf16* OB = (bf16*)(ws + WS_O); bf16* CK = (bf16*)(ws + WS_CK); bf16* CV = (bf16*)(ws + WS_CV);
        float* X = (float*)AIN(23);
        float* ST0 = (float*)(ws + WS_ST0); float* ST1 = (float*)(ws + WS_ST1);
        const int L = ph >> 3, sub = ph & 7, li = L >> 1; const bool ssm = (L & 1);
        if (sub == 0) {
#ifndef NO_CONV
 convert_phase(F, a, z, L);
#endif
 }
        else if (sub == 1) {
#if !defined(ONLY_SUB) || ONLY_SUB == 1
            pg8::StaticOrder S;
            if (!ssm) { pg8::Gemm g{XB, WA, M, 3072, D, D}; S.init(M, 3072, F.G, F.bid); pg8::EpiQKV E{BIG, X, li, L > 0 ? ST0 : (const float*)nullptr, (const float*)(ws + WS_CSA), (const float*)(ws + WS_BWA), (float*)(ws + WS_MR0), (PG8_LAS float*)(glds + 131072 + 8192)};
                pg8::gemm_phase<pg8::EpiQKV, pg8::StaticOrder, true, true>(glds, g, S, E, F.wave); }
            else { pg8::Gemm g{XB, WA, M, NPROJ_PAD, D, D}; S.init(M, NPROJ_PAD, F.G, F.bid); pg8::EpiSsmIn E{BIG, DT, ST0, (const float*)(ws + WS_CSA), (const float*)(ws + WS_BWA), (float*)(ws + WS_MR0), (PG8_LAS float*)(glds + 131072 + 8192)};
                pg8::gemm_phase<pg8::EpiSsmIn, pg8::StaticOrder, true, true>(glds, g, S, E, F.wave); }
#endif
        } else if (sub == 2) {
#ifndef NO_ATTN
            if (!ssm) attn_phase(F, AIN(7) + (size_t)li * 16 * 513, BIG, CK, CV, OB);
#endif
#ifndef NO_SSD
#ifdef PROBE_SSD
            if (ssm) for (int pass = 0; pass < 2; ++pass) { ssd_phase(F, a, z, li, BIG, DT, pass == 0 ? XB : nullptr);
                if (pass == 0) { XcdBarrier xb_; xb_.w0 = F.wave; xb_.bar = (unsigned*)AIN(24); xb_.x = xb_xcc_id(); xb_.st = (volatile LAS unsigned*)(glds + (LDS_BYTES - 16)); xcd_barrier(xb_); } }
#else
            if (ssm) ssd_phase(F, a, z, li, BIG, DT, nullptr);
#endif
#endif
        } else if (sub == 3) {
#if !defined(ONLY_SUB) || ONLY_SUB == 3
            pg8::StaticOrder S; S.init(M, D, F.G, F.bid); pg8::EpiResid E{XB, L > 0 ? (const float*)(ws + WS_MR0) : (const float*)nullptr, AIN(21) + (L > 0 ? L - 1 : 0) * D, AIN(22) + (L > 0 ? L - 1 : 0) * D, ST1, (PG8_LAS float*)(glds + 131072)};
#ifdef PROBE_S3
            { pg8::Gemm g0 = ssm ? pg8::Gemm{BIG, WB, M, D, 2048, LDP} : pg8::Gemm{OB, WB, M, D, D, D};
              pg8::EpiBf16Plain E0{ssm ? BIG + 2048 : BIG, ssm ? LDP : D, 0, (const float*)nullptr, (const float*)nullptr, (const float*)nullptr, (float*)nullptr, (PG8_LAS float*)(glds + 131072 + 8192)};
              pg8::gemm_phase<pg8::EpiBf16Plain, pg8::StaticOrder, true, true>(glds, g0, S, E0, F.wave);
              XcdBarrier xb_; xb_.w0 = F.wave; xb_.bar = (unsigned*)AIN(24); xb_.x = xb_xcc_id(); xb_.st = (volatile LAS unsigned*)(glds + (LDS_BYTES - 16)); xcd_barrier(xb_); }
#endif
            if (!ssm) { pg8::Gemm g{OB, WB, M, D, D, D}; pg8::gemm_phase<pg8::EpiResid, pg8::StaticOrder, true, true>(glds, g, S, E, F.wave); }
            else { pg8::Gemm g{BIG, WB, M, D, 2048, LDP}; pg8::gemm_phase<pg8::EpiResid, pg8::StaticOrder, true, true>(glds, g, S, E, F.wave); }
#endif
        } else if (sub == 4) ln_phase(F, X, XB, AIN(17) + L * D, AIN(18) + L * D);
        else if (sub == 5) {
#if !defined(ONLY_SUB) || ONLY_SUB == 5
 pg8::Gemm g{XB, WUP, M, DFF, D, D}; pg8::StaticOrder S; S.init(M, DFF, F.G, F.bid); pg8::EpiBf16Plain E{BIG, DFF, 1, ST1, (const float*)(ws + WS_CSU), (const float*)(ws + WS_BWU), (float*)(ws + WS_MR1), (PG8_LAS float*)(glds + 131072 + 8192)};
            pg8::gemm_phase<pg8::EpiBf16Plain, pg8::StaticOrder, true, true>(glds, g, S, E, F.wave);
#endif
 }
        else if (sub == 6) {
#if !defined(ONLY_SUB) || ONLY_SUB == 6
 pg8::Gemm g{BIG, WDN, M, D, DFF, DFF}; pg8::StaticOrder S; S.init(M, D, F.G, F.bid);
#ifdef PROBE_DN
            { pg8::EpiBf16Plain E0{(bf16*)(ws + WS_CK), D, 0, (const float*)nullptr, (const float*)nullptr, (const float*)nullptr, (float*)nullptr, (PG8_LAS float*)(glds + 131072 + 8192)};
              pg8::gemm_phase<pg8::EpiBf16Plain, pg8::StaticOrder, true, true>(glds, g, S, E0, F.wave);
              XcdBarrier xb_; xb_.w0 = F.wave; xb_.bar = (unsigned*)AIN(24); xb_.x = xb_xcc_id(); xb_.st = (volatile LAS unsigned*)(glds + (LDS_BYTES - 16)); xcd_barrier(xb_); }
#endif
 pg8::EpiResid E{XB, (const float*)(ws + WS_MR1), AIN(17) + L * D, AIN(18) + L * D, ST0, (PG8_LAS float*)(glds + 131072)};
            pg8::gemm_phase<pg8::EpiResid, pg8::StaticOrder, true, true>(glds, g, S, E, F.wave);
#endif
 }
        else ln_phase(F, X, XB, AIN(21) + L * D, AIN(22) + L * D);
        if (ph + 1 < a.ph_hi) { XcdBarrier xb_; xb_.w0 = F.wave; xb_.bar = (unsigned*)AIN(24); xb_.x = xb_xcc_id(); xb_.st = (volatile LAS unsigned*)(glds + (LDS_BYTES - 16)); xcd_barrier(xb_); }
      }
    }
}

extern "C" void kernel_launch(void* const* d_in, const int* in_sizes, int n_in, void* d_out, int out_size, void* d_ws, size_t ws_size, hipStream_t stream) {
    static int grid = 0;
    if (grid == 0) {
        if (n_in != 23 || ws_size < WS_END2) { fprintf(stderr, "kernel_launch: need 23 inputs and %zu bytes of workspace, got %d and %zu\n", (size_t)WS_END2, n_in, ws_size); grid = -1; return; }
        int dev = 0, cus = 0, per_cu = 0;
        hipGetDevice(&dev); hipDeviceGetAttribute(&cus, hipDeviceAttributeMultiprocessorCount, dev);
        if (hipFuncSetAttribute((const void*)fwd_megakernel, hipFuncAttributeMaxDynamicSharedMemorySize, LDS_BYTES) != hipSuccess) { fprintf(stderr, "kernel_launch: hipFuncSetAttribute failed\n"); grid = -1; return; }
        if (hipOccupancyMaxActiveBlocksPerMultiprocessor(&per_cu, (const void*)fwd_megakernel, 512, LDS_BYTES) != hipSuccess || per_cu < 1) per_cu = 1;
        (void)hipGetLastError();
        grid = cus * per_cu;
        if (grid % 8 != 0) { fprintf(stderr, "kernel_launch: grid %d is not a multiple of 8\n", grid); grid = -1; return; }
    }
    if (grid < 0) return;
    Args a{};
    for (int i = 0; i < 23; ++i) a.in[i] = (const float*)d_in[i];
    a.in[23] = (const float*)d_out; a.in[24] = (const float*)d_ws; a.ph_lo = 0; a.ph_hi = 32;
    void* args[] = {&a};
    hipError_t e = hipLaunchCooperativeKernel((const void*)fwd_megakernel, dim3(grid), dim3(512), args, LDS_BYTES, stream);
    if (e != hipSuccess) fprintf(stderr, "cooperative launch failed: %s (grid %d)\n", hipGetErrorString(e), grid);
}
```

Before: 10.55 ms.

## Split-K the sample rows of the MLP down-projection and add a reduce phase

The down-projection GEMM now covers only the prompt rows with the existing residual epilogue. The sample rows (DEC_BATCH x DEC_SEQ) go through an 8-way split-K GEMM that writes fp32 partials to workspace, and phase 7, previously skipped, becomes a new reduce phase. It sums the partials, applies the residual, and writes bf16 plus the LN statistics. The aim is to fill the tail where too few output tiles leave CUs idle. Several memory loops (weight transpose, fp32-to-bf16 conversion, layer norm) are also restructured to issue batched loads ahead of use, at the cost of extra workspace traffic, one more grid barrier, and more registers.

```diff
diff --git a/kernel.hip b/kernel.hip
--- a/kernel.hip
+++ b/kernel.hip
@@ -16,8 +16,8 @@
 __host__ __device__ __forceinline__ void stage_rc(int b, int& R, int& C) { const int st = b / 1024, sb = b % 1024, swz = sb ^ (((sb >> 9) & 1) << 5); R = (st >> 1) * 16 + swz / 64; C = (st & 1) * 32 + (swz % 64) / 2; }
 __host__ __device__ __forceinline__ int perm32(int rho) { const int n = rho >> 4, i = rho & 15; return 8 * (i >> 2) + 4 * n + (i & 3); }
 
-struct Unit { int pm, pn; };
-struct Gemm { const bf16_t* A; const bf16_t* Bt; int M, N, K, lda; };
+struct Unit { int pm, pn, kb; };
+struct Gemm { const bf16_t* A; const bf16_t* Bt; int M, N, K, lda, ldb; };
 
 struct StaticOrder {
     int nM, nN, nwg, G, c;
@@ -26,7 +26,7 @@
         const long L = (long)i * G + c; if (L >= nwg) return false;
         int wgid = (int)L; { const int q = nwg / NXCD, r = nwg % NXCD, xcd = wgid % NXCD, off = wgid / NXCD; wgid = (xcd < r ? xcd * (q + 1) : r * (q + 1) + (xcd - r) * q) + off; }
         const int nig = WGM * nN, gid = wgid / nig, fm = gid * WGM, gsz = (nM - fm) < WGM ? (nM - fm) : WGM;
-        u.pm = fm + ((wgid % nig) % gsz); u.pn = (wgid % nig) / gsz; return true;
+        u.pm = fm + ((wgid % nig) % gsz); u.pn = (wgid % nig) / gsz; u.kb = 0; return true;
     }
     __device__ __forceinline__ void a_ready(const Unit&) const {}
     __device__ __forceinline__ void done(const Unit&) const {}
@@ -42,9 +42,9 @@
     unsigned voffA[2], voffB[2];
 #pragma unroll
     for (int i = 0; i < 2; ++i) { int R, C; stage_rc(tid * 16 + i * 8192, R, C); const int Rb = Epi::PERM ? ((R & ~31) + perm32(R & 31)) : R;
-        voffA[i] = (unsigned)(R * g.lda + C) * 2u; voffB[i] = (unsigned)(Rb * K + C) * 2u; }
+        voffA[i] = (unsigned)(R * g.lda + C) * 2u; voffB[i] = (unsigned)(Rb * g.ldb + C) * 2u; }
     const size_t kstep = (size_t)(BK * 2);
-    const size_t hstepA = (size_t)HALF * g.lda * 2, hstepB = (size_t)HALF * K * 2;
+    const size_t hstepA = (size_t)HALF * g.lda * 2, hstepB = (size_t)HALF * g.ldb * 2;
     const size_t tstepA = 2 * hstepA, tstepB = 2 * hstepB;
     const unsigned ldsw = (unsigned)wid * 1024u;
     const int aoff = lds_byte(wr * 64 + fr, fq * 8), boff = lds_byte(wc * 32 + fr, fq * 8);
@@ -72,7 +72,7 @@
 #pragma unroll
                 for (int n = 0; n < 2; ++n) acc[a][b][m][n] = (f32x4){0.f, 0.f, 0.f, 0.f};
     bf16x8 At[4][2], B0[2][2], B1[2][2];
-    const char* cA = (const char*)g.A + (size_t)cur.pm * tstepA; const char* cB = (const char*)g.Bt + (size_t)cur.pn * tstepB;
+    const char* cA = (const char*)g.A + (size_t)cur.pm * tstepA + (size_t)cur.kb * K * 2; const char* cB = (const char*)g.Bt + (size_t)cur.pn * tstepB + (size_t)cur.kb * K * 2;
     S.a_ready(cur);
     if constexpr (Epi::HAS_PF) E.prefetch(cur, tid);
     if constexpr (SP2) {
@@ -90,7 +90,7 @@
     }
     for (;;) {
         const bool has_next = S.next(ui + 1, nxt);
-        const char* nA = has_next ? (const char*)g.A + (size_t)nxt.pm * tstepA : cA; const char* nB = has_next ? (const char*)g.Bt + (size_t)nxt.pn * tstepB : cB;
+        const char* nA = has_next ? (const char*)g.A + (size_t)nxt.pm * tstepA + (size_t)nxt.kb * K * 2 : cA; const char* nB = has_next ? (const char*)g.Bt + (size_t)nxt.pn * tstepB + (size_t)nxt.kb * K * 2 : cB;
         for (int t = 0; t < nt; t += 2) {
             const bool last = (t == nt - 2);
             if constexpr (Epi::HAS_WARM) { if (t == nt - 8) E.warm(cur, wid, lane, lds + 141312); }
@@ -298,6 +298,28 @@
         }
     }
 };
+struct SplitOrder { int G, c;
+    __device__ __forceinline__ bool next(int i, Unit& u) const { const int L = i * G + c; if (L >= 256) return false; const int t = L >> 3; u.pm = 256 + (t >> 2); u.pn = t & 3; u.kb = L & 7; return true; }
+    __device__ __forceinline__ void a_ready(const Unit&) const {}
+    __device__ __forceinline__ void done(const Unit&) const {}
+};
+struct EpiPartial {
+    static constexpr bool PERM = false, AFTER_DRAIN = false, HAS_PF = false, HAS_WARM = false;
+    float* SP;
+    __device__ __forceinline__ void operator()(const f32x4 (&acc)[2][2][4][2], const Unit& u, int wr, int wc, int fr, int fq) const {
+        asm volatile("" : "+v"(fr));
+        float* base = SP + (size_t)((((u.pm - 256) * 4 + u.pn) * 8 + u.kb)) * 65536 + (unsigned)((wr * 64 + fr) * 256 + wc * 32 + 4 * fq);
+#pragma unroll
+        for (int ai = 0; ai < 2; ++ai)
+#pragma unroll
+            for (int m = 0; m < 4; ++m) {
+#pragma unroll
+                for (int bj = 0; bj < 2; ++bj)
+#pragma unroll
+                    for (int n = 0; n < 2; ++n) *(f32x4*)(base + (unsigned)((ai * HALF + m * 16) * 256 + bj * HALF + n * 16)) = acc[ai][bj][m][n];
+                asm volatile("" ::: "memory"); }
+    }
+};
 struct EpiResid {
     static constexpr bool PERM = true, AFTER_DRAIN = false, HAS_PF = false, HAS_WARM = false;
     __device__ __forceinline__ void warm(const Unit& u, int wid, int lane, PG8_LAS unsigned char* dummy) const {
@@ -431,8 +453,14 @@
 
 __device__ __forceinline__ void transpose_item(const float* W, int K, int N, bf16* WT, float* scr, int item, int lane) {
     const int nblk = N / 32, kb = item / nblk, nb = item % nblk, k0 = 64 * kb, n0 = 32 * nb;
-#pragma unroll 8
-    for (int i = 0; i < 32; ++i) { const int kk = 2 * i + (lane >> 5); scr[kk * 33 + (lane & 31)] = W[(size_t)(k0 + kk) * N + n0 + (lane & 31)]; }
+    {
+        float tv[32]; const float* wp = W + (size_t)(k0 + (lane >> 5)) * N + n0 + (lane & 31);
+#pragma unroll
+        for (int i = 0; i < 32; ++i) tv[i] = wp[(size_t)(2 * i) * N];
+        asm volatile("" ::: "memory");
+#pragma unroll
+        for (int i = 0; i < 32; ++i) scr[(2 * i + (lane >> 5)) * 33 + (lane & 31)] = tv[i];
+    }
     asm volatile("s_waitcnt lgkmcnt(0)" ::: "memory");
     const int c = lane & 7;
 #pragma unroll
@@ -444,9 +472,14 @@
 __device__ __forceinline__ void transpose_fold_item(const float* W, int K, int N, bf16* WT, const float* g, const float* b, float* cs, float* bw, float* scr, int nb, int lane) {
     const int n0 = 32 * nb; float csp = 0.f, bwp = 0.f;
     for (int k0 = 0; k0 < K; k0 += 64) {
-#pragma unroll 8
-        for (int i = 0; i < 32; ++i) { const int kk = 2 * i + (lane >> 5); const float w = W[(size_t)(k0 + kk) * N + n0 + (lane & 31)];
-            const float wg = w * g[k0 + kk]; const float wr = bflo(pk2(wg, 0.f) & 0xffffu); scr[kk * 33 + (lane & 31)] = wr; csp += wr; bwp += w * b[k0 + kk]; }
+        {
+            float tv[32], tg[32], tb[32]; const float* wp = W + (size_t)(k0 + (lane >> 5)) * N + n0 + (lane & 31);
+#pragma unroll
+            for (int i = 0; i < 32; ++i) { tv[i] = wp[(size_t)(2 * i) * N]; tg[i] = g[k0 + 2 * i + (lane >> 5)]; tb[i] = b[k0 + 2 * i + (lane >> 5)]; }
+            asm volatile("" ::: "memory");
+#pragma unroll
+            for (int i = 0; i < 32; ++i) { const float wg = tv[i] * tg[i]; const float wr = bflo(pk2(wg, 0.f) & 0xffffu); scr[(2 * i + (lane >> 5)) * 33 + (lane & 31)] = wr; csp += wr; bwp += tv[i] * tb[i]; }
+        }
         asm volatile("s_waitcnt lgkmcnt(0)" ::: "memory");
         const int c = lane & 7;
 #pragma unroll
@@ -459,7 +492,16 @@
     if (lane < 32) { cs[n0 + lane] = csp; bw[n0 + lane] = bwp; }
 }
 __device__ __forceinline__ void cvt_stream(const float* src, bf16* dst, size_t n, size_t gtid, size_t gthreads) {
-    for (size_t i = gtid * 8; i < n; i += gthreads * 8) { const f32x4 a = *(const f32x4*)(src + i), b = *(const f32x4*)(src + i + 4);
+    const size_t step = gthreads * 8; size_t i = gtid * 8;
+    for (; i + 3 * step < n; i += 4 * step) {
+        f32x4 a[4], b[4];
+#pragma unroll
+        for (int j = 0; j < 4; ++j) { a[j] = *(const f32x4*)(src + i + j * step); b[j] = *(const f32x4*)(src + i + j * step + 4); }
+        asm volatile("" ::: "memory");
+#pragma unroll
+        for (int j = 0; j < 4; ++j) { u32x4 o; o.x = pk2(a[j][0], a[j][1]); o.y = pk2(a[j][2], a[j][3]); o.z = pk2(b[j][0], b[j][1]); o.w = pk2(b[j][2], b[j][3]); *(u32x4*)(dst + i + j * step) = o; }
+    }
+    for (; i < n; i += step) { const f32x4 a = *(const f32x4*)(src + i), b = *(const f32x4*)(src + i + 4);
         u32x4 o; o.x = pk2(a[0], a[1]); o.y = pk2(a[2], a[3]); o.z = pk2(b[0], b[1]); o.w = pk2(b[2], b[3]); *(u32x4*)(dst + i) = o; }
 }
 __device__ __forceinline__ void convert_phase(const Frame& F, const Args& a, int z, int L) {
@@ -490,9 +532,7 @@
     if (L == 0) {
         const size_t n = (size_t)M * D, np = (size_t)MP * D;
         bf16* XB = (bf16*)(ws + WS_XB);
-        for (size_t i = gtid * 8; i < n; i += gth * 8) { const float* src = i < np ? AIN(0) + i : AIN(1) + (i - np);
-            const f32x4 x0 = *(const f32x4*)src, x1 = *(const f32x4*)(src + 4);
-            u32x4 o; o.x = pk2(x0[0], x0[1]); o.y = pk2(x0[2], x0[3]); o.z = pk2(x1[0], x1[1]); o.w = pk2(x1[2], x1[3]); *(u32x4*)(XB + i) = o; }
+        cvt_stream(AIN(0), XB, np, gtid, gth); cvt_stream(AIN(1), XB + np, n - np, gtid, gth);
     }
 }
 __device__ __forceinline__ void ln_phase(const Frame& F, float* X, const bf16* XB, const float* g, const float* b) {
@@ -500,19 +540,30 @@
     f32x4 gv[4], bv[4];
 #pragma unroll
     for (int j = 0; j < 4; ++j) { gv[j] = *(const f32x4*)(g + 4 * F.lane + 256 * j); bv[j] = *(const f32x4*)(b + 4 * F.lane + 256 * j); }
-    for (int m = gw; m < M; m += NGW) {
+    auto ln_row = [&](const int m, const u32x2 (&w)[4]) __attribute__((always_inline)) {
         f32x4* xr = (f32x4*)(X + (size_t)m * D) + F.lane;
-        const u32x2* xb = (const u32x2*)(XB + (size_t)m * D) + F.lane;
         f32x4 v[4]; float s = 0.f;
 #pragma unroll
-        for (int j = 0; j < 4; ++j) { const u32x2 w = xb[64 * j]; v[j] = (f32x4){bflo(w.x), bfhi(w.x), bflo(w.y), bfhi(w.y)}; s += (v[j][0] + v[j][1]) + (v[j][2] + v[j][3]); }
+        for (int j = 0; j < 4; ++j) { v[j] = (f32x4){bflo(w[j].x), bfhi(w[j].x), bflo(w[j].y), bfhi(w[j].y)}; s += (v[j][0] + v[j][1]) + (v[j][2] + v[j][3]); }
         const float mean = wave_sum(s) * (1.f / D); float s2 = 0.f;
 #pragma unroll
         for (int j = 0; j < 4; ++j) { v[j] = v[j] - mean; s2 += (v[j][0] * v[j][0] + v[j][1] * v[j][1]) + (v[j][2] * v[j][2] + v[j][3] * v[j][3]); }
         const float rstd = 1.f / sqrtf(wave_sum(s2) * (1.f / D) + LN_EPS);
 #pragma unroll
         for (int j = 0; j < 4; ++j) xr[64 * j] = v[j] * rstd * gv[j] + bv[j];
-    }
+    };
+    int m = gw;
+    for (; m + NGW < M; m += 2 * NGW) {
+        u32x2 w0[4], w1[4]; const u32x2* xb0 = (const u32x2*)(XB + (size_t)m * D) + F.lane; const u32x2* xb1 = (const u32x2*)(XB + (size_t)(m + NGW) * D) + F.lane;
+#pragma unroll
+        for (int j = 0; j < 4; ++j) { w0[j] = xb0[64 * j]; w1[j] = xb1[64 * j]; }
+        asm volatile("" ::: "memory");
+        ln_row(m, w0); ln_row(m + NGW, w1);
+    }
+    for (; m < M; m += NGW) { u32x2 w0[4]; const u32x2* xb0 = (const u32x2*)(XB + (size_t)m * D) + F.lane;
+#pragma unroll
+        for (int j = 0; j < 4; ++j) w0[j] = xb0[64 * j];
+        ln_row(m, w0); }
 }
 
 __device__ __forceinline__ void attn_phase(const Frame& F, const float* relb, const bf16* QKV, const bf16* CK, const bf16* CV, bf16* O) {
@@ -847,6 +898,30 @@
           }
     }
 }
+__device__ __forceinline__ void sample_reduce_phase(const Frame& F, const float* SP, bf16* XB, const float* MR, const float* g, const float* b, float* ST) {
+    const int gw = F.bid * 8 + F.wave, NGW = F.G * 8, lane = F.lane;
+    for (int seg = gw; seg < MS * 4; seg += NGW) {
+        const int rowl = seg >> 2, pn = seg & 3, t = (rowl >> 8) * 4 + pn, rl = rowl & 255; const unsigned row = (unsigned)(MP + rowl);
+        const float* sp = SP + (size_t)(t * 8) * 65536 + (unsigned)(rl * 256 + 4 * lane);
+        f32x4 p[8];
+#pragma unroll
+        for (int ks = 0; ks < 8; ++ks) p[ks] = *(const f32x4*)(sp + (size_t)ks * 65536);
+        bf16* xp = XB + row * D + pn * 256 + 4 * lane;
+        const u32x2 xw = *(const u32x2*)xp; const f32x2_t mr = *(const f32x2_t*)(MR + 2 * row);
+        const f32x4 gg = *(const f32x4*)(g + pn * 256 + 4 * lane), bb = *(const f32x4*)(b + pn * 256 + 4 * lane);
+        asm volatile("" ::: "memory");
+        f32x4 acc = p[0];
+#pragma unroll
+        for (int ks = 1; ks < 8; ++ks) acc = acc + p[ks];
+        f32x4 x = (f32x4){bflo(xw.x), bfhi(xw.x), bflo(xw.y), bfhi(xw.y)};
+        x = (x - mr.x) * mr.y * gg + bb;
+        const f32x4 v = x * ALPHA + acc;
+        u32x2 w; w.x = pk2(v[0], v[1]); w.y = pk2(v[2], v[3]); *(u32x2*)xp = w;
+        const float s1 = wave_sum((v[0] + v[1]) + (v[2] + v[3])), s2 = wave_sum((v[0] * v[0] + v[1] * v[1]) + (v[2] * v[2] + v[3] * v[3]));
+        if (lane == 0) *(f32x2_t*)(ST + 8 * row + 2 * pn) = (f32x2_t){s1, s2};
+    }
+}
+
 __global__ void __launch_bounds__(512, 2) fwd_megakernel(Args a) {
     extern __shared__ __attribute__((aligned(16))) unsigned char lds[];
     cg::grid_group grid = cg::this_grid();
@@ -879,7 +954,7 @@
 #define REP_SYNC 1
 #endif
     for (int ph = a.ph_lo; ph < a.ph_hi; ++ph) {
-      const int sub_ = ph & 7; if (sub_ == 4 || (sub_ == 7 && ph != 31)) continue;
+      const int sub_ = ph & 7; if (sub_ == 4) continue;
       {
         { int t_ = wv0 * 64 + lane_id_(); asm volatile("" : "+v"(t_)); F.tid = t_; F.lane = t_ & 63; F.wave = wv0; }
         { int g_ = (int)gridDim.x, b_ = (int)blockIdx.x; asm volatile("" : "+s"(g_), "+s"(b_)); F.G = g_; F.bid = b_; }
@@ -899,9 +974,9 @@
         else if (sub == 1) {
 #if !defined(ONLY_SUB) || ONLY_SUB == 1
             pg8::StaticOrder S;
-            if (!ssm) { pg8::Gemm g{XB, WA, M, 3072, D, D}; S.init(M, 3072, F.G, F.bid); pg8::EpiQKV E{BIG, X, li, L > 0 ? ST0 : (const float*)nullptr, (const float*)(ws + WS_CSA), (const float*)(ws + WS_BWA), (float*)(ws + WS_MR0), (PG8_LAS float*)(glds + 131072 + 8192)};
+            if (!ssm) { pg8::Gemm g{XB, WA, M, 3072, D, D, D}; S.init(M, 3072, F.G, F.bid); pg8::EpiQKV E{BIG, X, li, L > 0 ? ST0 : (const float*)nullptr, (const float*)(ws + WS_CSA), (const float*)(ws + WS_BWA), (float*)(ws + WS_MR0), (PG8_LAS float*)(glds + 131072 + 8192)};
                 pg8::gemm_phase<pg8::EpiQKV, pg8::StaticOrder, true, true>(glds, g, S, E, F.wave); }
-            else { pg8::Gemm g{XB, WA, M, NPROJ_PAD, D, D}; S.init(M, NPROJ_PAD, F.G, F.bid); pg8::EpiSsmIn E{BIG, DT, ST0, (const float*)(ws + WS_CSA), (const float*)(ws + WS_BWA), (float*)(ws + WS_MR0), (PG8_LAS float*)(glds + 131072 + 8192)};
+            else { pg8::Gemm g{XB, WA, M, NPROJ_PAD, D, D, D}; S.init(M, NPROJ_PAD, F.G, F.bid); pg8::EpiSsmIn E{BIG, DT, ST0, (const float*)(ws + WS_CSA), (const float*)(ws + WS_BWA), (float*)(ws + WS_MR0), (PG8_LAS float*)(glds + 131072 + 8192)};
                 pg8::gemm_phase<pg8::EpiSsmIn, pg8::StaticOrder, true, true>(glds, g, S, E, F.wave); }
 #endif
         } else if (sub == 2) {
@@ -920,24 +995,24 @@
 #if !defined(ONLY_SUB) || ONLY_SUB == 3
             pg8::StaticOrder S; S.init(M, D, F.G, F.bid); pg8::EpiResid E{XB, L > 0 ? (const float*)(ws + WS_MR0) : (const float*)nullptr, AIN(21) + (L > 0 ? L - 1 : 0) * D, AIN(22) + (L > 0 ? L - 1 : 0) * D, ST1, (PG8_LAS float*)(glds + 131072)};
 #ifdef PROBE_S3
-            { pg8::Gemm g0 = ssm ? pg8::Gemm{BIG, WB, M, D, 2048, LDP} : pg8::Gemm{OB, WB, M, D, D, D};
+            { pg8::Gemm g0 = ssm ? pg8::Gemm{BIG, WB, M, D, 2048, LDP, 2048} : pg8::Gemm{OB, WB, M, D, D, D, D};
               pg8::EpiBf16Plain E0{ssm ? BIG + 2048 : BIG, ssm ? LDP : D, 0, (const float*)nullptr, (const float*)nullptr, (const float*)nullptr, (float*)nullptr, (PG8_LAS float*)(glds + 131072 + 8192)};
               pg8::gemm_phase<pg8::EpiBf16Plain, pg8::StaticOrder, true, true>(glds, g0, S, E0, F.wave);
               XcdBarrier xb_; xb_.w0 = F.wave; xb_.bar = (unsigned*)AIN(24); xb_.x = xb_xcc_id(); xb_.st = (volatile LAS unsigned*)(glds + (LDS_BYTES - 16)); xcd_barrier(xb_); }
 #endif
-            if (!ssm) { pg8::Gemm g{OB, WB, M, D, D, D}; pg8::gemm_phase<pg8::EpiResid, pg8::StaticOrder, true, true>(glds, g, S, E, F.wave); }
-            else { pg8::Gemm g{BIG, WB, M, D, 2048, LDP}; pg8::gemm_phase<pg8::EpiResid, pg8::StaticOrder, true, true>(glds, g, S, E, F.wave); }
+            if (!ssm) { pg8::Gemm g{OB, WB, M, D, D, D, D}; pg8::gemm_phase<pg8::EpiResid, pg8::StaticOrder, true, true>(glds, g, S, E, F.wave); }
+            else { pg8::Gemm g{BIG, WB, M, D, 2048, LDP, 2048}; pg8::gemm_phase<pg8::EpiResid, pg8::StaticOrder, true, true>(glds, g, S, E, F.wave); }
 #endif
         } else if (sub == 4) ln_phase(F, X, XB, AIN(17) + L * D, AIN(18) + L * D);
         else if (sub == 5) {
 #if !defined(ONLY_SUB) || ONLY_SUB == 5
- pg8::Gemm g{XB, WUP, M, DFF, D, D}; pg8::StaticOrder S; S.init(M, DFF, F.G, F.bid); pg8::EpiBf16Plain E{BIG, DFF, 1, ST1, (const float*)(ws + WS_CSU), (const float*)(ws + WS_BWU), (float*)(ws + WS_MR1), (PG8_LAS float*)(glds + 131072 + 8192)};
+ pg8::Gemm g{XB, WUP, M, DFF, D, D, D}; pg8::StaticOrder S; S.init(M, DFF, F.G, F.bid); pg8::EpiBf16Plain E{BIG, DFF, 1, ST1, (const float*)(ws + WS_CSU), (const float*)(ws + WS_BWU), (float*)(ws + WS_MR1), (PG8_LAS float*)(glds + 131072 + 8192)};
             pg8::gemm_phase<pg8::EpiBf16Plain, pg8::StaticOrder, true, true>(glds, g, S, E, F.wave);
 #endif
  }
         else if (sub == 6) {
 #if !defined(ONLY_SUB) || ONLY_SUB == 6
- pg8::Gemm g{BIG, WDN, M, D, DFF, DFF}; pg8::StaticOrder S; S.init(M, D, F.G, F.bid);
+ pg8::Gemm g{BIG, WDN, M, D, DFF, DFF, DFF}; pg8::StaticOrder S; S.init(MP, D, F.G, F.bid);
 #ifdef PROBE_DN
             { pg8::EpiBf16Plain E0{(bf16*)(ws + WS_CK), D, 0, (const float*)nullptr, (const float*)nullptr, (const float*)nullptr, (float*)nullptr, (PG8_LAS float*)(glds + 131072 + 8192)};
               pg8::gemm_phase<pg8::EpiBf16Plain, pg8::StaticOrder, true, true>(glds, g, S, E0, F.wave);
@@ -945,9 +1020,13 @@
 #endif
  pg8::EpiResid E{XB, (const float*)(ws + WS_MR1), AIN(17) + L * D, AIN(18) + L * D, ST0, (PG8_LAS float*)(glds + 131072)};
             pg8::gemm_phase<pg8::EpiResid, pg8::StaticOrder, true, true>(glds, g, S, E, F.wave);
+            { pg8::Gemm g2{BIG, WDN, M, D, DFF / 8, DFF, DFF}; pg8::SplitOrder S2{F.G, F.bid}; pg8::EpiPartial E2{(float*)(ws + WS_CK)};
+              pg8::gemm_phase<pg8::EpiPartial, pg8::SplitOrder, true, true>(glds, g2, S2, E2, F.wave); }
 #endif
  }
-        else ln_phase(F, X, XB, AIN(21) + L * D, AIN(22) + L * D);
+        else { sample_reduce_phase(F, (const float*)(ws + WS_CK), XB, (const float*)(ws + WS_MR1), AIN(17) + L * D, AIN(18) + L * D, ST0);
+            if (ph == 31) { { XcdBarrier xb_; xb_.w0 = F.wave; xb_.bar = (unsigned*)AIN(24); xb_.x = xb_xcc_id(); xb_.st = (volatile LAS unsigned*)(glds + (LDS_BYTES - 16)); xcd_barrier(xb_); }
+                ln_phase(F, X, XB, AIN(21) + L * D, AIN(22) + L * D); } }
         if (ph + 1 < a.ph_hi) { XcdBarrier xb_; xb_.w0 = F.wave; xb_.bar = (unsigned*)AIN(24); xb_.x = xb_xcc_id(); xb_.st = (volatile LAS unsigned*)(glds + (LDS_BYTES - 16)); xcd_barrier(xb_); }
       }
     }
```

After: 10.44 ms. Within noise of the previous version (-1.1%).
